# Kernel tuning notes

Measured on AMD Instinct MI355X. Metric: run time of the kernel, lower is better.

Reference implementation:

```python
"""Bidirectional hybrid encoder trunk: DEPTH interleaved layers.

Even layers use 2-D neighbourhood attention over the (ROWS x GRID_W) token grid.
Odd layers use a multi-scale centred pooling mixer (PoolFormer style).
Every layer is followed by a SwiGLU FFN and a gated per-layer input embedding
(Gemma-3n style). Pre-RMSNorm, plain residual adds, one final RMSNorm.

Inputs:  x (BATCH, SEQ, D_MODEL) float32, p (DEPTH, BATCH, SEQ, PLE_DIM) float32,
         plus per-layer parameters.
Output:  (BATCH, SEQ, D_MODEL)
"""
import jax, jax.numpy as jnp
from jax import lax

D_MODEL = 2048
BATCH = 4
SEQ = 2048
DEPTH = 4

GRID_W = 64
N_HEADS = 64
HEAD_DIM = D_MODEL // N_HEADS
WIN_H = 8
WIN_W = 16
POOL_WINDOWS = (2, 4, 8, 16)
N_GROUPS = len(POOL_WINDOWS)
GROUP_CH = D_MODEL // N_GROUPS
D_FF = ((8 * D_MODEL + 3 * 256 - 1) // (3 * 256)) * 256
PLE_DIM = 256
N_MIXERS = 2
N_ATTN = (DEPTH + 1) // 2
N_POOL = DEPTH // 2
RMS_EPS = 1e-6


def rms_norm(x, g):
    xf = x.astype(jnp.float32)
    y = xf * lax.rsqrt(jnp.mean(xf * xf, axis=-1, keepdims=True) + RMS_EPS)
    return (y * g.astype(jnp.float32)).astype(x.dtype)


def neighbourhood_attention(h, w_qkv, b_qkv, w_o, rpb):
    """2-D neighbourhood attention; h (B, S, D), rpb (H, 2*WIN_H-1, 2*WIN_W-1)."""
    B, S, _ = h.shape
    rows = S // GRID_W
    kh = min(WIN_H, rows)
    qkv = (h @ w_qkv + b_qkv).reshape(B, S, 3, N_HEADS, HEAD_DIM)
    q = qkv[:, :, 0] * (HEAD_DIM ** -0.5)
    k = qkv[:, :, 1]
    v = qkv[:, :, 2]

    qc = jnp.arange(GRID_W)[:, None]
    kc = jnp.arange(GRID_W)[None, :]
    c_start = jnp.clip(qc - WIN_W // 2, 0, GRID_W - WIN_W)
    col_mask = (kc >= c_start) & (kc < c_start + WIN_W)
    dc_idx = jnp.clip(kc - qc, -(WIN_W - 1), WIN_W - 1) + (WIN_W - 1)
    mask = jnp.broadcast_to(col_mask[:, None, :], (GRID_W, kh, GRID_W)).reshape(GRID_W, kh * GRID_W)
    neg = jnp.finfo(jnp.float32).min

    def row_block(r):
        r_start = jnp.clip(r - kh // 2, 0, rows - kh)
        qb = lax.dynamic_slice_in_dim(q, r * GRID_W, GRID_W, axis=1)
        kb = lax.dynamic_slice_in_dim(k, r_start * GRID_W, kh * GRID_W, axis=1)
        vb = lax.dynamic_slice_in_dim(v, r_start * GRID_W, kh * GRID_W, axis=1)
        dr_idx = r_start + jnp.arange(kh) - r + (WIN_H - 1)
        bias = rpb[:, dr_idx[None, :, None], dc_idx[:, None, :]]
        bias = bias.reshape(N_HEADS, GRID_W, kh * GRID_W).astype(jnp.float32)
        s = jnp.einsum('bqhd,bkhd->bhqk', qb, kb).astype(jnp.float32) + bias[None]
        s = jnp.where(mask[None, None], s, neg)
        pr = jax.nn.softmax(s, axis=-1).astype(vb.dtype)
        return jnp.einsum('bhqk,bkhd->bqhd', pr, vb)

    o = lax.map(row_block, jnp.arange(rows))
    o = jnp.transpose(o, (1, 0, 2, 3, 4)).reshape(B, S, N_HEADS * HEAD_DIM)
    return o @ w_o


def multiscale_pool(h, w_pool, scale):
    """Centred mean pooling (windows 2/4/8/16 per channel group) minus identity,
    per-group linear map, per-channel scale. h (B, S, D)."""
    B, S, D = h.shape
    hf = h.astype(jnp.float32)
    csum = jnp.concatenate([jnp.zeros((B, 1, D), jnp.float32), lax.cumsum(hf, axis=1)], axis=1)
    csum = csum.reshape(B, S + 1, N_GROUPS, GROUP_CH)
    t = jnp.arange(S)
    means = []
    for g, w in enumerate(POOL_WINDOWS):
        lo = jnp.clip(t - w // 2, 0, S)
        hi = jnp.clip(t + w - w // 2, 0, S)
        cnt = (hi - lo).astype(jnp.float32)
        cg = csum[:, :, g]
        seg = jnp.take(cg, hi, axis=1) - jnp.take(cg, lo, axis=1)
        means.append(seg / cnt[None, :, None])
    pooled = jnp.stack(means, axis=2)
    mixed = (pooled - hf.reshape(B, S, N_GROUPS, GROUP_CH)).astype(h.dtype)
    out = jnp.einsum('bsgc,gce->bsge', mixed, w_pool).reshape(B, S, D)
    return out * scale


def swiglu(h, w_gate, w_up, w_down):
    return (jax.nn.silu(h @ w_gate) * (h @ w_up)) @ w_down


def setup_inputs(seed: int = 0) -> dict:
    key = jax.random.key(seed)
    ks = jax.random.split(key, 24)
    f32 = jnp.float32
    nrm = lambda k, shape, s: jax.random.normal(k, shape, f32) * s
    gain = lambda k, shape: 1.0 + 0.01 * jax.random.normal(k, shape, f32)
    return {
        "x": nrm(ks[0], (BATCH, SEQ, D_MODEL), 1.0),
        "p": nrm(ks[1], (DEPTH, BATCH, SEQ, PLE_DIM), 1.0),
        "attn_norm_g": gain(ks[2], (N_ATTN, D_MODEL)),
        "w_qkv": nrm(ks[3], (N_ATTN, D_MODEL, 3 * D_MODEL), D_MODEL ** -0.5),
        "b_qkv": nrm(ks[4], (N_ATTN, 3 * D_MODEL), 0.01),
        "w_o": nrm(ks[5], (N_ATTN, D_MODEL, D_MODEL), D_MODEL ** -0.5),
        "rpb": nrm(ks[6], (N_ATTN, N_HEADS, 2 * WIN_H - 1, 2 * WIN_W - 1), 0.1),
        "pool_norm_g": gain(ks[7], (N_POOL, D_MODEL)),
        "w_pool": nrm(ks[8], (N_POOL, N_GROUPS, GROUP_CH, GROUP_CH), GROUP_CH ** -0.5),
        "pool_scale": 1.0 + 0.1 * jax.random.normal(ks[9], (N_POOL, D_MODEL), f32),
        "ffn_norm_g": gain(ks[10], (DEPTH, D_MODEL)),
        "w_gate": nrm(ks[11], (DEPTH, D_MODEL, D_FF), D_MODEL ** -0.5),
        "w_up": nrm(ks[12], (DEPTH, D_MODEL, D_FF), D_MODEL ** -0.5),
        "w_down": nrm(ks[13], (DEPTH, D_FF, D_MODEL), D_FF ** -0.5),
        "ple_norm_g": gain(ks[14], (DEPTH, D_MODEL)),
        "w_ple_gate": nrm(ks[15], (DEPTH, D_MODEL, D_MODEL), D_MODEL ** -0.5),
        "b_ple_gate": nrm(ks[16], (DEPTH, D_MODEL), 0.01),
        "w_ple_proj": nrm(ks[17], (DEPTH, PLE_DIM, D_MODEL), PLE_DIM ** -0.5),
        "final_norm_g": gain(ks[18], (D_MODEL,)),
    }


def reference(x, p, attn_norm_g, w_qkv, b_qkv, w_o, rpb, pool_norm_g, w_pool, pool_scale,
              ffn_norm_g, w_gate, w_up, w_down, ple_norm_g, w_ple_gate, b_ple_gate,
              w_ple_proj, final_norm_g):
    for i in range(DEPTH):
        j = i // N_MIXERS
        if i % N_MIXERS == 0:
            x = x + neighbourhood_attention(rms_norm(x, attn_norm_g[j]), w_qkv[j], b_qkv[j], w_o[j], rpb[j])
        else:
            x = x + multiscale_pool(rms_norm(x, pool_norm_g[j]), w_pool[j], pool_scale[j])
        x = x + swiglu(rms_norm(x, ffn_norm_g[i]), w_gate[i], w_up[i], w_down[i])
        gate = jax.nn.sigmoid(rms_norm(x, ple_norm_g[i]) @ w_ple_gate[i] + b_ple_gate[i])
        x = x + (p[i] @ w_ple_proj[i]) * gate
    return rms_norm(x, final_norm_g)
```

## Files before the change

### kernel.hip

```cpp
#include <hip/hip_runtime.h>
#include <hip/hip_cooperative_groups.h>
#include <cstdio>
#include <cstdint>
namespace cg = cooperative_groups;

#define LAS __attribute__((address_space(3)))
typedef unsigned short bf16_t;
typedef short bf16x8 __attribute__((ext_vector_type(8)));
typedef float f32x4 __attribute__((ext_vector_type(4)));
typedef unsigned u32x4 __attribute__((ext_vector_type(4)));
typedef unsigned u32x2 __attribute__((ext_vector_type(2)));

constexpr int D = 2048, NTOK = 8192, SEQ = 2048, DFF = 5632, PLE = 256, NH = 64, HD = 32, DEPTH = 4;
constexpr float RMS_EPS = 1e-6f;
constexpr float LOG2E = 1.4426950408889634f;
constexpr float QSCALE = 0.17677669529663687f * LOG2E;

constexpr size_t MiB = 1u << 20;
constexpr size_t WS_WQK = 0;
constexpr size_t WS_WV = WS_WQK + 32 * MiB;
constexpr size_t WS_WO = WS_WV + 16 * MiB;
constexpr size_t WS_WPOOL = WS_WO + 16 * MiB;
constexpr size_t WS_WGU = WS_WPOOL + 4 * MiB;
constexpr size_t WS_WD = WS_WGU + 176 * MiB;
constexpr size_t WS_WPG = WS_WD + 88 * MiB;
constexpr size_t WS_WPP = WS_WPG + 32 * MiB;
constexpr size_t WS_PB = WS_WPP + 4 * MiB;
constexpr size_t WS_X = WS_PB + 16 * MiB;
constexpr size_t WS_H = WS_X + 64 * MiB;
constexpr size_t WS_QK = WS_H + 32 * MiB;
constexpr size_t WS_VT = WS_QK + 64 * MiB;
constexpr size_t WS_ACT = WS_QK;
constexpr size_t WS_O = WS_VT + 32 * MiB;
constexpr size_t WS_PP = WS_O + 32 * MiB;
constexpr size_t WS_SSQ = WS_PP + 32 * MiB;
constexpr size_t WS_H2 = WS_SSQ + 1 * MiB;
constexpr size_t WS_BAR = WS_H2 + 32 * MiB;
constexpr size_t WS_END = WS_BAR + 1 * MiB;

constexpr int NWAVES = 8;
constexpr int LDS_BYTES = 147456;

namespace pg8 {
constexpr int BM = 256, BK = 64, HALF = 128, HTB = HALF * BK * 2, NXCD = 8, WGM = 8;

__host__ __device__ __forceinline__ int lds_byte(int r, int c) { const int st = (r >> 4) * 2 + (c >> 5), rr = r & 15, cc = c & 31, ob = rr * 64 + cc * 2; return st * 1024 + (ob ^ (((ob >> 9) & 1) << 5)); }
__host__ __device__ __forceinline__ void stage_rc(int b, int& R, int& C) { const int st = b / 1024, sb = b % 1024, swz = sb ^ (((sb >> 9) & 1) << 5); R = (st >> 1) * 16 + swz / 64; C = (st & 1) * 32 + (swz % 64) / 2; }
__host__ __device__ __forceinline__ int perm32(int rho) { const int n = rho >> 4, i = rho & 15; return 8 * (i >> 2) + 4 * n + (i & 3); }

struct Unit { int pm, pn; };
struct Gemm { const bf16_t* A; const bf16_t* Bt; int M, N, K, lda, agrp_shift, agrp_cols; };

struct StaticOrder {
    int nM, nN, nwg, G, c;
    __device__ void init(int M, int N, int G_, int c_) { asm volatile("" : "+s"(c_)); nM = M / BM; nN = N / BM; nwg = nM * nN; G = G_; c = c_; }
    __device__ bool next(int i, Unit& u) const {
        const long L = (long)i * G + c; if (L >= nwg) return false;
        int wgid = (int)L; { const int q = nwg / NXCD, r = nwg % NXCD, xcd = wgid % NXCD, off = wgid / NXCD; wgid = (xcd < r ? xcd * (q + 1) : r * (q + 1) + (xcd - r) * q) + off; }
        const int nig = WGM * nN, gid = wgid / nig, fm = gid * WGM, gsz = (nM - fm) < WGM ? (nM - fm) : WGM;
        u.pm = fm + ((wgid % nig) % gsz); u.pn = (wgid % nig) / gsz; return true;
    }
};

__device__ __forceinline__ unsigned cvt_pk_bf16(float lo, float hi) { unsigned r; asm("v_cvt_pk_bf16_f32 %0, %1, %2" : "=v"(r) : "v"(lo), "v"(hi)); return r; }
__device__ __forceinline__ float bf_lo(unsigned w) { return __builtin_bit_cast(float, w << 16); }
__device__ __forceinline__ float bf_hi(unsigned w) { return __builtin_bit_cast(float, w & 0xffff0000u); }

typedef f32x4 Acc[2][2][4][2];

__device__ __forceinline__ float rms_r(float ssq) { return 1.f / sqrtf(ssq * (1.f / D) + RMS_EPS); }
__device__ __forceinline__ void ssq_add(float* p, float v) { __hip_atomic_fetch_add(p, v, __ATOMIC_RELAXED, __HIP_MEMORY_SCOPE_AGENT); }

struct EpiBf16 {
    bf16_t* O; int ldc; const float* bias; const float* ssq; int nscale_tiles; float bscale;
    __device__ __forceinline__ void operator()(const Acc& acc, const Unit& u, int wr, int wc, int fr, int fq) const {
        const int row0 = u.pm * BM + wr * 64 + fr, col0 = u.pn * BM + wc * 32 + 8 * fq;
        const float bs = (u.pn < nscale_tiles) ? bscale : 1.f;
        f32x4 bv[2][2];
#pragma unroll
        for (int bj = 0; bj < 2; ++bj)
#pragma unroll
            for (int n = 0; n < 2; ++n) bv[bj][n] = bias ? *(const f32x4*)(bias + col0 + bj * HALF + 4 * n) * bs : (f32x4){0.f, 0.f, 0.f, 0.f};
        float rrv[8];
#pragma unroll
        for (int q = 0; q < 8; ++q) rrv[q] = ssq ? ssq[row0 + (q >> 2) * HALF + (q & 3) * 16] : 0.f;
#pragma unroll
        for (int ai = 0; ai < 2; ++ai)
#pragma unroll
            for (int m = 0; m < 4; ++m) {
                const int row = row0 + ai * HALF + m * 16;
                const float rr = ssq ? rms_r(rrv[ai * 4 + m]) : 1.f;
                bf16_t* rowp = O + (size_t)row * ldc + col0;
#pragma unroll
                for (int bj = 0; bj < 2; ++bj) {
                    const f32x4 v0 = acc[ai][bj][m][0] * rr + bv[bj][0], v1 = acc[ai][bj][m][1] * rr + bv[bj][1];
                    u32x4 w; w.x = cvt_pk_bf16(v0[0], v0[1]); w.y = cvt_pk_bf16(v0[2], v0[3]); w.z = cvt_pk_bf16(v1[0], v1[1]); w.w = cvt_pk_bf16(v1[2], v1[3]);
                    *(u32x4*)(rowp + bj * HALF) = w;
                }
            }
    }
};

struct EpiVT {
    bf16_t* O; const float* bias; const float* ssq;
    __device__ __forceinline__ void operator()(const Acc& acc, const Unit& u, int wr, int wc, int fr, int fq) const {
        const int row0 = u.pm * BM + wr * 64 + fr, col0 = u.pn * BM + wc * 32 + 8 * fq;
        f32x4 rv[2][2];
#pragma unroll
        for (int bj = 0; bj < 2; ++bj)
#pragma unroll
            for (int n = 0; n < 2; ++n) { const f32x4 s = *(const f32x4*)(ssq + col0 + bj * HALF + 4 * n); rv[bj][n] = (f32x4){rms_r(s[0]), rms_r(s[1]), rms_r(s[2]), rms_r(s[3])}; }
        float brv[8];
#pragma unroll
        for (int q = 0; q < 8; ++q) brv[q] = bias[row0 + (q >> 2) * HALF + (q & 3) * 16];
#pragma unroll
        for (int ai = 0; ai < 2; ++ai)
#pragma unroll
            for (int m = 0; m < 4; ++m) {
                const int row = row0 + ai * HALF + m * 16;
                const float br = brv[ai * 4 + m];
                bf16_t* rowp = O + (size_t)row * NTOK + col0;
#pragma unroll
                for (int bj = 0; bj < 2; ++bj) {
                    const f32x4 v0 = acc[ai][bj][m][0] * rv[bj][0] + br, v1 = acc[ai][bj][m][1] * rv[bj][1] + br;
                    u32x4 w; w.x = cvt_pk_bf16(v0[0], v0[1]); w.y = cvt_pk_bf16(v0[2], v0[3]); w.z = cvt_pk_bf16(v1[0], v1[1]); w.w = cvt_pk_bf16(v1[2], v1[3]);
                    *(u32x4*)(rowp + bj * HALF) = w;
                }
            }
    }
};

struct EpiResid {
    const float* xin; float* xout; bf16_t* xb; float* ssq_out;
    __device__ __forceinline__ void operator()(Acc& acc, const Unit& u, int wr, int wc, int fr, int fq) const {
        const int row0 = u.pm * BM + wr * 64 + fr, col0 = u.pn * BM + wc * 32 + 8 * fq;
        const size_t base = (size_t)row0 * D + col0;
        f32x4 xv[2][2][2];
        float ssv[8];
#define ER_LOAD(ai, mp) _Pragma("unroll") for (int mm = 0; mm < 2; ++mm) _Pragma("unroll") for (int bj = 0; bj < 2; ++bj) { const size_t off = base + (size_t)((ai) * HALF + (2 * (mp) + mm) * 16) * D + bj * HALF; \
            xv[mm][bj][0] = *(const f32x4*)(xin + off); xv[mm][bj][1] = *(const f32x4*)(xin + off + 4); }
#define ER_ADD(ai, mp) _Pragma("unroll") for (int mm = 0; mm < 2; ++mm) _Pragma("unroll") for (int bj = 0; bj < 2; ++bj) { acc[ai][bj][2 * (mp) + mm][0] += xv[mm][bj][0]; acc[ai][bj][2 * (mp) + mm][1] += xv[mm][bj][1]; }
#define ER_STORE(ai, mp) _Pragma("unroll") for (int mm = 0; mm < 2; ++mm) { float ss = 0.f; _Pragma("unroll") for (int bj = 0; bj < 2; ++bj) { const size_t off = base + (size_t)((ai) * HALF + (2 * (mp) + mm) * 16) * D + bj * HALF; \
            const f32x4 x0 = acc[ai][bj][2 * (mp) + mm][0], x1 = acc[ai][bj][2 * (mp) + mm][1]; \
            *(f32x4*)(xout + off) = x0; *(f32x4*)(xout + off + 4) = x1; \
            u32x4 w; w.x = cvt_pk_bf16(x0[0], x0[1]); w.y = cvt_pk_bf16(x0[2], x0[3]); w.z = cvt_pk_bf16(x1[0], x1[1]); w.w = cvt_pk_bf16(x1[2], x1[3]); \
            *(u32x4*)(xb + off) = w; \
            ss += (x0[0] * x0[0] + x0[1] * x0[1]) + (x0[2] * x0[2] + x0[3] * x0[3]) + (x1[0] * x1[0] + x1[1] * x1[1]) + (x1[2] * x1[2] + x1[3] * x1[3]); } \
            ssv[(ai) * 4 + 2 * (mp) + mm] = ss; }
        ER_LOAD(0, 0); ER_ADD(0, 0); ER_LOAD(0, 1); ER_STORE(0, 0); ER_ADD(0, 1); ER_LOAD(1, 0); ER_STORE(0, 1); ER_ADD(1, 0); ER_LOAD(1, 1); ER_STORE(1, 0); ER_ADD(1, 1); ER_STORE(1, 1);
#undef ER_LOAD
#undef ER_ADD
#undef ER_STORE
#pragma unroll
        for (int q = 0; q < 8; ++q) { ssv[q] += __shfl_xor(ssv[q], 16); }
#pragma unroll
        for (int q = 0; q < 8; ++q) { ssv[q] += __shfl_xor(ssv[q], 32); }
        if (fq == 0) {
#pragma unroll
            for (int q = 0; q < 8; ++q) ssq_add(ssq_out + row0 + (q >> 2) * HALF + (q & 3) * 16, ssv[q]);
        }
    }
};

struct EpiGU {
    bf16_t* O; const float* ssq;
    __device__ __forceinline__ void operator()(const Acc& acc, const Unit& u, int wr, int wc, int fr, int fq) const {
        const int row0 = u.pm * BM + wr * 64 + fr, col0 = u.pn * HALF + wc * 32 + 8 * fq;
        float rrv[8];
#pragma unroll
        for (int q = 0; q < 8; ++q) rrv[q] = ssq[row0 + (q >> 2) * HALF + (q & 3) * 16];
#pragma unroll
        for (int ai = 0; ai < 2; ++ai)
#pragma unroll
            for (int m = 0; m < 4; ++m) {
                const int row = row0 + ai * HALF + m * 16;
                const float rr = rms_r(rrv[ai * 4 + m]);
                float r[8];
#pragma unroll
                for (int n = 0; n < 2; ++n)
#pragma unroll
                    for (int j = 0; j < 4; ++j) {
                        const float g = acc[ai][0][m][n][j] * rr, up = acc[ai][1][m][n][j] * rr;
                        r[n * 4 + j] = g * __builtin_amdgcn_rcpf(1.f + __builtin_amdgcn_exp2f(-g * LOG2E)) * up;
                    }
                u32x4 w; w.x = cvt_pk_bf16(r[0], r[1]); w.y = cvt_pk_bf16(r[2], r[3]); w.z = cvt_pk_bf16(r[4], r[5]); w.w = cvt_pk_bf16(r[6], r[7]);
                *(u32x4*)(O + (size_t)row * DFF + col0) = w;
            }
    }
};

struct EpiPle {
    float* x; bf16_t* xb; const bf16_t* pp; const float* bias; const float* ssq_in; float* ssq_out;
    __device__ __forceinline__ void operator()(Acc& acc, const Unit& u, int wr, int wc, int fr, int fq) const {
        const int row0 = u.pm * BM + wr * 64 + fr, col0 = u.pn * BM + wc * 32 + 8 * fq;
        const size_t base = (size_t)row0 * D + col0;
        f32x4 bv[2][2];
#pragma unroll
        for (int bj = 0; bj < 2; ++bj)
#pragma unroll
            for (int n = 0; n < 2; ++n) bv[bj][n] = *(const f32x4*)(bias + col0 + bj * HALF + 4 * n);
        float rrv[8], ssv[8];
#pragma unroll
        for (int q = 0; q < 8; ++q) rrv[q] = ssq_in[row0 + (q >> 2) * HALF + (q & 3) * 16];
        f32x4 xv[2][2][2]; u32x4 pv[2][2];
#define EP_LOAD(ai, mp) _Pragma("unroll") for (int mm = 0; mm < 2; ++mm) _Pragma("unroll") for (int bj = 0; bj < 2; ++bj) { const size_t off = base + (size_t)((ai) * HALF + (2 * (mp) + mm) * 16) * D + bj * HALF; \
            xv[mm][bj][0] = *(const f32x4*)(x + off); xv[mm][bj][1] = *(const f32x4*)(x + off + 4); pv[mm][bj] = *(const u32x4*)(pp + off); }
#define EP_ADD(ai, mp) _Pragma("unroll") for (int mm = 0; mm < 2; ++mm) { const float rr = rms_r(rrv[(ai) * 4 + 2 * (mp) + mm]); _Pragma("unroll") for (int bj = 0; bj < 2; ++bj) { \
            const u32x4 pw = pv[mm][bj]; \
            const f32x4 p0 = {bf_lo(pw.x), bf_hi(pw.x), bf_lo(pw.y), bf_hi(pw.y)}, p1 = {bf_lo(pw.z), bf_hi(pw.z), bf_lo(pw.w), bf_hi(pw.w)}; \
            const f32x4 a0 = acc[ai][bj][2 * (mp) + mm][0] * rr + bv[bj][0], a1 = acc[ai][bj][2 * (mp) + mm][1] * rr + bv[bj][1]; \
            f32x4 x0 = xv[mm][bj][0], x1 = xv[mm][bj][1]; \
            _Pragma("unroll") for (int j = 0; j < 4; ++j) { \
                x0[j] += p0[j] * __builtin_amdgcn_rcpf(1.f + __builtin_amdgcn_exp2f(-a0[j] * LOG2E)); \
                x1[j] += p1[j] * __builtin_amdgcn_rcpf(1.f + __builtin_amdgcn_exp2f(-a1[j] * LOG2E)); } \
            acc[ai][bj][2 * (mp) + mm][0] = x0; acc[ai][bj][2 * (mp) + mm][1] = x1; } }
#define EP_STORE(ai, mp) _Pragma("unroll") for (int mm = 0; mm < 2; ++mm) { float ss = 0.f; _Pragma("unroll") for (int bj = 0; bj < 2; ++bj) { const size_t off = base + (size_t)((ai) * HALF + (2 * (mp) + mm) * 16) * D + bj * HALF; \
            const f32x4 x0 = acc[ai][bj][2 * (mp) + mm][0], x1 = acc[ai][bj][2 * (mp) + mm][1]; \
            *(f32x4*)(x + off) = x0; *(f32x4*)(x + off + 4) = x1; \
            u32x4 w; w.x = cvt_pk_bf16(x0[0], x0[1]); w.y = cvt_pk_bf16(x0[2], x0[3]); w.z = cvt_pk_bf16(x1[0], x1[1]); w.w = cvt_pk_bf16(x1[2], x1[3]); \
            *(u32x4*)(xb + off) = w; \
            ss += (x0[0] * x0[0] + x0[1] * x0[1]) + (x0[2] * x0[2] + x0[3] * x0[3]) + (x1[0] * x1[0] + x1[1] * x1[1]) + (x1[2] * x1[2] + x1[3] * x1[3]); } \
            ssv[(ai) * 4 + 2 * (mp) + mm] = ss; }
        EP_LOAD(0, 0); EP_ADD(0, 0); EP_LOAD(0, 1); EP_STORE(0, 0); EP_ADD(0, 1); EP_LOAD(1, 0); EP_STORE(0, 1); EP_ADD(1, 0); EP_LOAD(1, 1); EP_STORE(1, 0); EP_ADD(1, 1); EP_STORE(1, 1);
#undef EP_LOAD
#undef EP_ADD
#undef EP_STORE
#pragma unroll
        for (int q = 0; q < 8; ++q) { ssv[q] += __shfl_xor(ssv[q], 16); }
#pragma unroll
        for (int q = 0; q < 8; ++q) { ssv[q] += __shfl_xor(ssv[q], 32); }
        if (fq == 0) {
#pragma unroll
            for (int q = 0; q < 8; ++q) ssq_add(ssq_out + row0 + (q >> 2) * HALF + (q & 3) * 16, ssv[q]);
        }
    }
};

template <class Epi>
__device__ __forceinline__ void gemm_phase(LAS unsigned char* lds, const Gemm g, const StaticOrder& S, const Epi& E) {
    int tid = threadIdx.x; asm volatile("" : "+v"(tid));
    const int wid = __builtin_amdgcn_readfirstlane(tid >> 6), lane = tid & 63, wr = wid >> 2, wc = wid & 3, fr = lane & 15, fq = lane >> 4;
    const int K = g.K, nt = K / BK, lda = g.lda;
    unsigned voffA[2], voffB[2];
#pragma unroll
    for (int i = 0; i < 2; ++i) { int R, C; stage_rc(tid * 16 + i * 8192, R, C); const int Rb = (R & ~31) + perm32(R & 31);
        voffA[i] = (unsigned)(R * lda + C) * 2u; voffB[i] = (unsigned)(Rb * K + C) * 2u; }
    const size_t kstep = (size_t)(BK * 2);
    const size_t hstepA = (size_t)HALF * lda * 2, hstepB = (size_t)HALF * K * 2;
    const size_t tstepA = 2 * hstepA, tstepB = 2 * hstepB;
    const unsigned ldsw = (unsigned)wid * 1024u;
    const int aoff = lds_byte(wr * 64 + fr, fq * 8), boff = lds_byte(wc * 32 + fr, fq * 8);
#define PG8_SA(b, h) (((b) * 2 + (h)) * HTB)
#define PG8_SB(b, h) ((4 + (b) * 2 + (h)) * HTB)
#define PG8_STAGE(bufoff, gbase, voff) do { _Pragma("unroll") for (int _i = 0; _i < 2; ++_i) \
        __builtin_amdgcn_global_load_lds((const unsigned*)((const char*)(gbase) + (voff)[_i]), (LAS unsigned*)(lds + (bufoff) + ldsw + _i * 8192), 16, 0, 0); } while (0)
#define PG8_LDA(dst, b, h) do { _Pragma("unroll") for (int m = 0; m < 4; ++m) _Pragma("unroll") for (int k = 0; k < 2; ++k) dst[m][k] = *(const LAS bf16x8*)(lds + PG8_SA(b, h) + aoff + m * 2048 + k * 1024); } while (0)
#define PG8_LDB(dst, b, h) do { _Pragma("unroll") for (int n = 0; n < 2; ++n) _Pragma("unroll") for (int k = 0; k < 2; ++k) dst[n][k] = *(const LAS bf16x8*)(lds + PG8_SB(b, h) + boff + n * 2048 + k * 1024); } while (0)
#define PG8_MMA(ai, bj, At, Bt) do { __builtin_amdgcn_s_setprio(1); _Pragma("unroll") for (int m = 0; m < 4; ++m) _Pragma("unroll") for (int n = 0; n < 2; ++n) _Pragma("unroll") for (int k = 0; k < 2; ++k) \
        acc[ai][bj][m][n] = __builtin_amdgcn_mfma_f32_16x16x32_bf16(Bt[n][k], At[m][k], acc[ai][bj][m][n], 0, 0, 0); __builtin_amdgcn_s_setprio(0); } while (0)
#define PG8_WAIT_V(n) asm volatile("s_waitcnt vmcnt(" #n ")" ::: "memory")
#define PG8_WAIT_L(n) asm volatile("s_waitcnt lgkmcnt(" #n ")" ::: "memory")
#define PG8_BAR __builtin_amdgcn_s_barrier()
#define PG8_SCHED __builtin_amdgcn_sched_barrier(0)
#define PG8_AOFF(u) ((size_t)(u).pm * tstepA + (size_t)(((u).pn >> g.agrp_shift) * g.agrp_cols) * 2)
    Unit cur, nxt; int ui = 0;
    if (!S.next(0, cur)) return;
    f32x4 acc[2][2][4][2];
#pragma unroll
    for (int a = 0; a < 2; ++a)
#pragma unroll
        for (int b = 0; b < 2; ++b)
#pragma unroll
            for (int m = 0; m < 4; ++m)
#pragma unroll
                for (int n = 0; n < 2; ++n) acc[a][b][m][n] = (f32x4){0.f, 0.f, 0.f, 0.f};
    bf16x8 At[4][2], B0[2][2], B1[2][2];
    const char* cA = (const char*)g.A + PG8_AOFF(cur); const char* cB = (const char*)g.Bt + (size_t)cur.pn * tstepB;
    PG8_STAGE(PG8_SB(0, 0), cB, voffB); PG8_STAGE(PG8_SB(0, 1), cB + hstepB, voffB); PG8_STAGE(PG8_SA(0, 0), cA, voffA); PG8_STAGE(PG8_SA(0, 1), cA + hstepA, voffA);
    if (wr == 1) PG8_BAR;
    PG8_WAIT_V(2); PG8_BAR;
    PG8_STAGE(PG8_SB(1, 0), cB + kstep, voffB); PG8_STAGE(PG8_SA(1, 0), cA + kstep, voffA); PG8_STAGE(PG8_SB(1, 1), cB + hstepB + kstep, voffB);
    PG8_WAIT_V(6); PG8_BAR;
    for (;;) {
        const bool has_next = S.next(ui + 1, nxt);
        const char* nA = has_next ? (const char*)g.A + PG8_AOFF(nxt) : cA; const char* nB = has_next ? (const char*)g.Bt + (size_t)nxt.pn * tstepB : cB;
        for (int t = 0; t < nt; t += 2) {
            const bool last = (t == nt - 2);
            const char* a1 = cA + (size_t)(t + 1) * kstep;
            const char* a2 = last ? nA : cA + (size_t)(t + 2) * kstep; const char* b2 = last ? nB : cB + (size_t)(t + 2) * kstep;
            const char* a3 = a2 + kstep; const char* b3 = b2 + kstep;
            PG8_LDB(B0, 0, 0); PG8_LDB(B1, 0, 1); PG8_SCHED; PG8_LDA(At, 0, 0); PG8_STAGE(PG8_SA(1, 1), a1 + hstepA, voffA);
            PG8_WAIT_V(8); PG8_WAIT_L(0); PG8_BAR; PG8_MMA(0, 0, At, B0); PG8_MMA(0, 1, At, B1); PG8_BAR; PG8_SCHED;
            PG8_LDA(At, 0, 1); PG8_STAGE(PG8_SB(0, 0), b2, voffB); PG8_STAGE(PG8_SB(0, 1), b2 + hstepB, voffB); PG8_STAGE(PG8_SA(0, 0), a2, voffA);
            PG8_WAIT_V(8); PG8_WAIT_L(0); PG8_BAR; PG8_MMA(1, 0, At, B0); PG8_MMA(1, 1, At, B1); PG8_BAR; PG8_SCHED;
            PG8_LDB(B0, 1, 0); PG8_LDB(B1, 1, 1); PG8_SCHED; PG8_LDA(At, 1, 0); PG8_STAGE(PG8_SA(0, 1), a2 + hstepA, voffA);
            PG8_WAIT_V(8); PG8_WAIT_L(0); PG8_BAR; PG8_MMA(0, 0, At, B0); PG8_MMA(0, 1, At, B1); PG8_BAR; PG8_SCHED;
            PG8_LDA(At, 1, 1); PG8_STAGE(PG8_SB(1, 0), b3, voffB); PG8_STAGE(PG8_SB(1, 1), b3 + hstepB, voffB); PG8_STAGE(PG8_SA(1, 0), a3, voffA);
            PG8_WAIT_V(8); PG8_WAIT_L(0); PG8_BAR; PG8_MMA(1, 0, At, B0); PG8_MMA(1, 1, At, B1); PG8_BAR; PG8_SCHED;
        }
        if (wr == 0) PG8_BAR;
        E(acc, cur, wr, wc, fr, fq);
        if (!has_next) break;
#pragma unroll
        for (int a = 0; a < 2; ++a)
#pragma unroll
            for (int b = 0; b < 2; ++b)
#pragma unroll
                for (int m = 0; m < 4; ++m)
#pragma unroll
                    for (int n = 0; n < 2; ++n) acc[a][b][m][n] = (f32x4){0.f, 0.f, 0.f, 0.f};
        cur = nxt; cA = nA; cB = nB; ++ui;
        if (wr == 1) PG8_BAR;
    }
    PG8_WAIT_V(0);
    PG8_BAR;
#undef PG8_SA
#undef PG8_SB
#undef PG8_STAGE
#undef PG8_LDA
#undef PG8_LDB
#undef PG8_MMA
#undef PG8_WAIT_V
#undef PG8_WAIT_L
#undef PG8_BAR
#undef PG8_SCHED
#undef PG8_AOFF
}
}

using pg8::cvt_pk_bf16;

__device__ __forceinline__ float wave_sum(float v) {
#pragma unroll
    for (int o = 1; o < 64; o <<= 1) v += __shfl_xor(v, o);
    return v;
}

__device__ __forceinline__ void conv_item(const float* __restrict__ W, int N, bf16_t* __restrict__ WT, int ldk, int mode, int row_off, int n_lo, int nblk,
                                          const float* __restrict__ sn, const float* __restrict__ gk, float sc, LAS float* scr, int item, int lane) {
    const int kb = item / nblk, nb = item % nblk, k0 = 64 * kb, n0 = n_lo + 32 * nb;
    const float s = sc * (sn ? sn[n0 + (lane & 31)] : 1.f);
    const float* wp = W + (size_t)(k0 + (lane >> 5)) * N + n0 + (lane & 31);
    float v[32];
#pragma unroll
    for (int i = 0; i < 32; ++i) v[i] = __builtin_nontemporal_load(wp + (size_t)(2 * i) * N);
#pragma unroll
    for (int i = 0; i < 32; ++i) scr[(2 * i + (lane >> 5)) * 33 + (lane & 31)] = v[i] * s;
    asm volatile("s_waitcnt lgkmcnt(0)" ::: "memory");
    const int c = lane & 7;
    f32x4 g0 = {1.f, 1.f, 1.f, 1.f}, g1 = g0;
    if (gk) { g0 = *(const f32x4*)(gk + k0 + 8 * c); g1 = *(const f32x4*)(gk + k0 + 8 * c + 4); }
    const int nn0 = n0 - n_lo;
    const int drow0 = (mode == 0) ? row_off + nn0 : 256 * (nn0 >> 7) + 128 * (mode - 1) + (nn0 & 127);
#pragma unroll
    for (int j = 0; j < 4; ++j) { const int n = (lane >> 3) + 8 * j; const LAS float* sp = scr + (8 * c) * 33 + n;
        u32x4 o; o.x = cvt_pk_bf16(sp[0 * 33] * g0[0], sp[1 * 33] * g0[1]); o.y = cvt_pk_bf16(sp[2 * 33] * g0[2], sp[3 * 33] * g0[3]);
        o.z = cvt_pk_bf16(sp[4 * 33] * g1[0], sp[5 * 33] * g1[1]); o.w = cvt_pk_bf16(sp[6 * 33] * g1[2], sp[7 * 33] * g1[3]);
        *(u32x4*)(WT + (size_t)(drow0 + n) * ldk + k0 + 8 * c) = o; }
    asm volatile("s_waitcnt lgkmcnt(0)" ::: "memory");
}
__device__ __forceinline__ void conv_mat(const float* W, int K, int N, bf16_t* WT, int mode, int row_off, int n_lo, int n_hi, const float* sn, const float* gk, float sc,
                                         LAS float* scr, int& rot, int gw, int NGW, int lane) {
    const int nblk = (n_hi - n_lo) >> 5, nitems = (K >> 6) * nblk;
    int it = gw - rot; if (it < 0) it += NGW;
    for (; it < nitems; it += NGW) conv_item(W, N, WT, K, mode, row_off, n_lo, nblk, sn, gk, sc, scr, it, lane);
    rot = (rot + nitems) % NGW;
}

__device__ __forceinline__ void xb_ssq_phase(const float* __restrict__ x, bf16_t* __restrict__ xb, float* __restrict__ ssq, int gw, int NGW, int lane) {
    for (int m = gw; m < NTOK; m += NGW) {
        const f32x4* xr = (const f32x4*)(x + (size_t)m * D) + lane;
        f32x4 v[8]; float s = 0.f;
#pragma unroll
        for (int j = 0; j < 8; ++j) { v[j] = xr[64 * j]; s += (v[j].x * v[j].x + v[j].y * v[j].y) + (v[j].z * v[j].z + v[j].w * v[j].w); }
        s = wave_sum(s);
        u32x2* o8 = (u32x2*)(xb + (size_t)m * D) + lane;
#pragma unroll
        for (int j = 0; j < 8; ++j) { u32x2 w; w.x = cvt_pk_bf16(v[j].x, v[j].y); w.y = cvt_pk_bf16(v[j].z, v[j].w); o8[64 * j] = w; }
        if (lane == 0) ssq[m] = s;
    }
}
__device__ __forceinline__ void final_norm_phase(const float* __restrict__ x, const float* __restrict__ ssq, const float* __restrict__ g, float* __restrict__ out, int gtid, int nthr) {
    for (int idx = gtid; idx < NTOK * (D / 4); idx += nthr) {
        const int row = idx >> 9, c4 = idx & 511;
        const float r = pg8::rms_r(ssq[row]);
        ((f32x4*)out)[idx] = ((const f32x4*)x)[idx] * r * ((const f32x4*)g)[c4];
    }
}

__device__ __forceinline__ void poolmix_phase(const bf16_t* __restrict__ XB, const float* __restrict__ ssq, const float* __restrict__ g, bf16_t* __restrict__ MX, int gtid, int nthr) {
    for (int idx = gtid; idx < NTOK * (D / 8); idx += nthr) {
        const int tg = idx >> 8, ch = (idx & 255) * 8, grp = ch >> 9, w = 2 << grp;
        const int t = tg & (SEQ - 1);
        const int lo = max(t - (w >> 1), 0), hi = min(t + w - (w >> 1), SEQ);
        float a[8];
#pragma unroll
        for (int e = 0; e < 8; ++e) a[e] = 0.f;
        const bf16_t* base = XB + (size_t)(tg - t) * D + ch;
        const float* sb = ssq + (tg - t);
        for (int tt = lo; tt < hi; ++tt) {
            const u32x4 v = *(const u32x4*)(base + (size_t)tt * D);
            const float r = pg8::rms_r(sb[tt]);
            a[0] += pg8::bf_lo(v.x) * r; a[1] += pg8::bf_hi(v.x) * r; a[2] += pg8::bf_lo(v.y) * r; a[3] += pg8::bf_hi(v.y) * r;
            a[4] += pg8::bf_lo(v.z) * r; a[5] += pg8::bf_hi(v.z) * r; a[6] += pg8::bf_lo(v.w) * r; a[7] += pg8::bf_hi(v.w) * r;
        }
        const float inv = 1.f / (float)(hi - lo), rs = pg8::rms_r(sb[t]);
        const u32x4 sv = *(const u32x4*)(base + (size_t)t * D);
        const f32x4 g0 = *(const f32x4*)(g + ch), g1 = *(const f32x4*)(g + ch + 4);
        u32x4 o;
        o.x = cvt_pk_bf16((a[0] * inv - pg8::bf_lo(sv.x) * rs) * g0[0], (a[1] * inv - pg8::bf_hi(sv.x) * rs) * g0[1]);
        o.y = cvt_pk_bf16((a[2] * inv - pg8::bf_lo(sv.y) * rs) * g0[2], (a[3] * inv - pg8::bf_hi(sv.y) * rs) * g0[3]);
        o.z = cvt_pk_bf16((a[4] * inv - pg8::bf_lo(sv.z) * rs) * g1[0], (a[5] * inv - pg8::bf_hi(sv.z) * rs) * g1[1]);
        o.w = cvt_pk_bf16((a[6] * inv - pg8::bf_lo(sv.w) * rs) * g1[2], (a[7] * inv - pg8::bf_hi(sv.w) * rs) * g1[3]);
        *(u32x4*)(MX + (size_t)tg * D + ch) = o;
    }
}

__device__ __forceinline__ f32x4 mfma16(bf16x8 a, bf16x8 b, f32x4 c) { return __builtin_amdgcn_mfma_f32_16x16x32_bf16(a, b, c, 0, 0, 0); }

constexpr int AT_K = 0, AT_V = 61440, AT_B = 122880, AT_BCOPY = 3840 + 64;

__device__ __forceinline__ void attn_qblock(const bf16_t* __restrict__ QK, bf16_t* __restrict__ O, LAS unsigned char* lds,
                                            size_t tok0, int r, int r_start, int il0, int j, int h, int ql, int fq) {
    const int cs = (j == 0) ? 0 : (j == 1) ? 8 : (j == 2) ? 24 : 32;
    const int qc = 16 * j + ql;
    const int c_start = min(max(qc - 8, 0), 48);
    const size_t qtok = tok0 + (size_t)r * 64 + qc;
    const bf16x8 qf = *(const bf16x8*)(QK + qtok * 4096 + h * 32 + fq * 8);
    const int t = cs + 8 * (ql >> 2) + (ql & 3);
    const LAS unsigned char* kp = lds + AT_K + (il0 * 64 + t) * 64 + ((fq ^ ((t >> 3) & 3)) * 16);
    const int x0 = cs + 8 * fq - qc + 31;
    const LAS unsigned char* bp = lds + AT_B + (x0 & 3) * AT_BCOPY + ((r_start - r + 7) * 64 + (x0 & ~3)) * 4;
    const LAS unsigned char* vp = lds + AT_V + (il0 * 32 + ql) * 128 + ((((cs >> 3) + fq) ^ ((ql >> 1) & 7)) * 16);
    const int kc0 = cs + 8 * fq - c_start;
    f32x4 sx[8], sy[8];
#pragma unroll
    for (int i = 0; i < 8; ++i) {
        const bf16x8 kx = *(const LAS bf16x8*)(kp + i * 4096), ky = *(const LAS bf16x8*)(kp + i * 4096 + 256);
        const f32x4 z = {0.f, 0.f, 0.f, 0.f};
        sx[i] = mfma16(kx, qf, z); sy[i] = mfma16(ky, qf, z);
    }
    float mx = -INFINITY;
#pragma unroll
    for (int i = 0; i < 8; ++i) {
        const f32x4 b0 = *(const LAS f32x4*)(bp + i * 256), b1 = *(const LAS f32x4*)(bp + i * 256 + 16);
#pragma unroll
        for (int e = 0; e < 4; ++e) {
            const float v = ((unsigned)(kc0 + e) < 16u) ? sx[i][e] + b0[e] : -INFINITY;
            const float w = ((unsigned)(kc0 + e + 4) < 16u) ? sy[i][e] + b1[e] : -INFINITY;
            sx[i][e] = v; sy[i][e] = w; mx = fmaxf(mx, fmaxf(v, w));
        }
    }
    mx = fmaxf(mx, __shfl_xor(mx, 16)); mx = fmaxf(mx, __shfl_xor(mx, 32));
    float l = 0.f;
    f32x4 o0 = {0.f, 0.f, 0.f, 0.f}, o1 = {0.f, 0.f, 0.f, 0.f};
#pragma unroll
    for (int i = 0; i < 8; ++i) {
        float p[8];
#pragma unroll
        for (int e = 0; e < 4; ++e) { p[e] = __builtin_amdgcn_exp2f(sx[i][e] - mx); p[e + 4] = __builtin_amdgcn_exp2f(sy[i][e] - mx); }
        l += ((p[0] + p[1]) + (p[2] + p[3])) + ((p[4] + p[5]) + (p[6] + p[7]));
        u32x4 pw; pw.x = cvt_pk_bf16(p[0], p[1]); pw.y = cvt_pk_bf16(p[2], p[3]); pw.z = cvt_pk_bf16(p[4], p[5]); pw.w = cvt_pk_bf16(p[6], p[7]);
        const bf16x8 pf = __builtin_bit_cast(bf16x8, pw);
        const bf16x8 v0 = *(const LAS bf16x8*)(vp + i * 4096), v1 = *(const LAS bf16x8*)(vp + i * 4096 + 2048);
        o0 = mfma16(v0, pf, o0); o1 = mfma16(v1, pf, o1);
    }
    l += __shfl_xor(l, 16); l += __shfl_xor(l, 32);
    const float inv = 1.f / l;
    bf16_t* op = O + qtok * D + h * 32 + 4 * fq;
    u32x2 w0, w1;
    w0.x = cvt_pk_bf16(o0[0] * inv, o0[1] * inv); w0.y = cvt_pk_bf16(o0[2] * inv, o0[3] * inv);
    w1.x = cvt_pk_bf16(o1[0] * inv, o1[1] * inv); w1.y = cvt_pk_bf16(o1[2] * inv, o1[3] * inv);
    *(u32x2*)op = w0; *(u32x2*)(op + 16) = w1;
}

__device__ __forceinline__ void attn_phase(const bf16_t* __restrict__ QK, const bf16_t* __restrict__ VT, const float* __restrict__ rpb, bf16_t* O, LAS unsigned char* lds, int tid, int wave, int lane) {
    const int ql = lane & 15, fq = lane >> 4;
    for (int u = blockIdx.x; u < 1024; u += gridDim.x) {
        const int h = (u & 7) * 8 + ((u >> 3) & 7), rg = (u >> 6) & 3, b = u >> 8;
        const int r_lo = min(max(8 * rg - 4, 0), 24), r_hi = min(max(8 * rg + 3, 0), 24) + 7, nrows = r_hi - r_lo + 1;
        const size_t tok0 = (size_t)b * SEQ;
        {
            const bf16_t* src = QK + (tok0 + (size_t)r_lo * 64) * 4096 + 2048 + h * 32;
            for (int idx = tid; idx < nrows * 256; idx += NWAVES * 64) {
                const int it = idx >> 2, ch = idx & 3, tt = it & 63;
                const u32x4 v = *(const u32x4*)(src + (size_t)it * 4096 + ch * 8);
                *(LAS u32x4*)(lds + AT_K + it * 64 + ((ch ^ ((tt >> 3) & 3)) * 16)) = v;
            }
        }
        {
            const int d = tid >> 4;
            const bf16_t* src = VT + (size_t)(h * 32 + d) * NTOK + tok0 + (size_t)r_lo * 64;
            for (int ic = tid & 15; ic < nrows * 8; ic += 16) {
                const u32x4 v = *(const u32x4*)(src + ic * 8);
                *(LAS u32x4*)(lds + AT_V + ((ic >> 3) * 32 + d) * 128 + (((ic & 7) ^ ((d >> 1) & 7)) * 16)) = v;
            }
        }
        for (int idx = tid; idx < 4 * 960; idx += NWAVES * 64) {
            const int c = idx / 960, rem = idx - c * 960, dr = rem >> 6, x = rem & 63, xi = x - 16 + c;
            *(LAS float*)(lds + AT_B + c * AT_BCOPY + rem * 4) = (xi >= 0 && xi < 31) ? rpb[(h * 15 + dr) * 31 + xi] * LOG2E : 0.f;
        }
        __syncthreads();
        {
            const int r = 8 * rg + wave, r_start = min(max(r - 4, 0), 24), il0 = r_start - r_lo;
#pragma unroll 1
            for (int j = 0; j < 4; ++j) attn_qblock(QK, O, lds, tok0, r, r_start, il0, j, h, ql, fq);
        }
        __syncthreads();
    }
}

#define XB_TMO      128
#define XB_XCNT(j)  (256  + 64 * (j))
#define XB_XSUB(j)  (1280 + 64 * (j))
#define XB_XGEN(j)  (2304 + 64 * (j))
#define XB_TOP      3328
#define XB_TOPGEN   3392
#define XCD_BAR_WORDS 3456
#define XB_SPIN_CAP (1u << 22)
__device__ __forceinline__ unsigned xb_ld(unsigned* p)              { return __hip_atomic_load(p, __ATOMIC_RELAXED, __HIP_MEMORY_SCOPE_AGENT); }
__device__ __forceinline__ unsigned xb_add(unsigned* p, unsigned v) { return __hip_atomic_fetch_add(p, v, __ATOMIC_RELAXED, __HIP_MEMORY_SCOPE_AGENT); }
__device__ __forceinline__ unsigned xb_xcc_id() { return (unsigned)__builtin_amdgcn_s_getreg((3 << 11) | 20) & 0xFu; }
#define XB_SPIN(cond, bar) do { unsigned _sp = 0; while (cond) { __builtin_amdgcn_s_sleep(1); \
    if ((++_sp & 255u) == 0u) { if (xb_ld(&(bar)[XB_TMO])) break; if (_sp > XB_SPIN_CAP) { atomicAdd(&(bar)[XB_TMO], 1u); break; } } } } while (0)
struct XcdBarrier { unsigned* bar; unsigned x; volatile LAS unsigned* st; };
__device__ __forceinline__ void xcd_barrier_complete(unsigned* bar, unsigned x, unsigned& nloc, unsigned& nx) {
    const unsigned G = gridDim.x * gridDim.y * gridDim.z;
    unsigned sum, cnt, mine, sp = 0u;
    for (;;) {
        sum = 0u; cnt = 0u; mine = 0u;
#pragma unroll
        for (unsigned j = 0; j < 16; ++j) { const unsigned c = xb_ld(&bar[XB_XCNT(j)]); sum += c; cnt += (c > 0u) ? 1u : 0u; mine = (j == x) ? c : mine; }
        if (sum == G) break;
        __builtin_amdgcn_s_sleep(1);
        if ((++sp & 255u) == 0u) { if (xb_ld(&bar[XB_TMO])) break; if (sp > XB_SPIN_CAP) { atomicAdd(&bar[XB_TMO], 1u); break; } }
    }
    nloc = mine > 0u ? mine : 1u; nx = cnt > 0u ? cnt : 1u;
}
__device__ __forceinline__ void xcd_barrier(const XcdBarrier& b) {
    asm volatile("s_waitcnt vmcnt(0)" ::: "memory");
    __syncthreads();
    if (threadIdx.x == 0) {
        unsigned* bar = b.bar;
        __builtin_amdgcn_s_waitcnt(0);
        unsigned nloc = b.st[0], nx = b.st[1];
        if (nloc == 0u) { xcd_barrier_complete(bar, b.x, nloc, nx); b.st[0] = nloc; b.st[1] = nx; }
        const unsigned old = xb_add(&bar[XB_XSUB(b.x)], 1u);
        const unsigned gen = old / nloc;
        if (old + 1u == (gen + 1u) * nloc) {
            __builtin_amdgcn_fence(__ATOMIC_RELEASE, "agent");
            asm volatile("s_waitcnt vmcnt(0)" ::: "memory");
            const unsigned og = xb_add(&bar[XB_TOP], 1u);
            const unsigned tg = og / nx;
            if (og + 1u == (tg + 1u) * nx) xb_add(&bar[XB_TOPGEN], 1u);
            else XB_SPIN(xb_ld(&bar[XB_TOPGEN]) == tg, bar);
            __builtin_amdgcn_fence(__ATOMIC_ACQUIRE, "agent");
            xb_add(&bar[XB_XGEN(b.x)], 1u);
            asm volatile("s_waitcnt vmcnt(0)" ::: "memory");
        } else {
            XB_SPIN(xb_ld(&bar[XB_XGEN(b.x)]) == gen, bar);
            __builtin_amdgcn_fence(__ATOMIC_ACQUIRE, "agent");
            asm volatile("s_waitcnt vmcnt(0)" ::: "memory");
        }
    }
    __syncthreads();
}

struct Args { const float* in[19]; float* out; unsigned char* ws; };

typedef const __attribute__((address_space(4))) Args* ArgsP;
__device__ __forceinline__ ArgsP get_args() { ArgsP p = (ArgsP)__builtin_amdgcn_kernarg_segment_ptr(); asm volatile("" : "+s"(p)); return p; }
#define WSP(off) ((bf16_t*)(A->ws + (off)))

__global__ void __launch_bounds__(NWAVES * 64, 2) fwd_megakernel(Args args_unused) {
    extern __shared__ __attribute__((aligned(16))) unsigned char lds_raw[];
    LAS unsigned char* lds = (LAS unsigned char*)lds_raw;
    cg::grid_group grid = cg::this_grid();
    const int G = gridDim.x;
    volatile LAS unsigned* bar_st = (volatile LAS unsigned*)(lds + LDS_BYTES - 16);
    if (threadIdx.x == 0) { bar_st[0] = 0u; bar_st[1] = 0u; }
    __syncthreads();
#define GRID_BAR() do { ArgsP A_ = get_args(); XcdBarrier b_; b_.bar = (unsigned*)(A_->ws + WS_BAR); b_.x = xb_xcc_id(); b_.st = bar_st; xcd_barrier(b_); } while (0)
#define IDS() int tid_ = threadIdx.x; asm volatile("" : "+v"(tid_)); const int lane = tid_ & 63, wave = __builtin_amdgcn_readfirstlane(tid_ >> 6); \
    const int gw = blockIdx.x * NWAVES + wave, NGW = gridDim.x * NWAVES, gtid = blockIdx.x * (NWAVES * 64) + tid_, nthr = gridDim.x * NWAVES * 64; (void)lane; (void)gw; (void)NGW; (void)gtid; (void)nthr;

    {
        ArgsP A = get_args(); IDS();
        LAS float* scr = (LAS float*)(lds + wave * 16384);
        int rot = 0;
#pragma unroll 1
        for (int j = 0; j < 2; ++j) {
            const float* wq = A->in[3] + (size_t)j * D * 3 * D; const float* ga = A->in[2] + j * D;
            conv_mat(wq, D, 3 * D, WSP(WS_WQK) + (size_t)j * 4096 * D, 0, 0, 0, 2048, nullptr, ga, QSCALE, scr, rot, gw, NGW, lane);
            conv_mat(wq, D, 3 * D, WSP(WS_WQK) + (size_t)j * 4096 * D, 0, 2048, 2048, 4096, nullptr, ga, 1.f, scr, rot, gw, NGW, lane);
            conv_mat(wq, D, 3 * D, WSP(WS_WV) + (size_t)j * D * D, 0, 0, 4096, 6144, nullptr, ga, 1.f, scr, rot, gw, NGW, lane);
            conv_mat(A->in[5] + (size_t)j * D * D, D, D, WSP(WS_WO) + (size_t)j * D * D, 0, 0, 0, D, nullptr, nullptr, 1.f, scr, rot, gw, NGW, lane);
#pragma unroll 1
            for (int gI = 0; gI < 4; ++gI)
                conv_mat(A->in[8] + ((size_t)j * 4 + gI) * 512 * 512, 512, 512, WSP(WS_WPOOL) + (size_t)j * D * 512, 0, gI * 512, 0, 512, A->in[9] + j * D + gI * 512, nullptr, 1.f, scr, rot, gw, NGW, lane);
        }
#pragma unroll 1
        for (int i = 0; i < DEPTH; ++i) {
            bf16_t* wgu_t = WSP(WS_WGU) + (size_t)i * 2 * DFF * D;
            conv_mat(A->in[11] + (size_t)i * D * DFF, D, DFF, wgu_t, 1, 0, 0, DFF, nullptr, A->in[10] + i * D, 1.f, scr, rot, gw, NGW, lane);
            conv_mat(A->in[12] + (size_t)i * D * DFF, D, DFF, wgu_t, 2, 0, 0, DFF, nullptr, A->in[10] + i * D, 1.f, scr, rot, gw, NGW, lane);
            conv_mat(A->in[13] + (size_t)i * DFF * D, DFF, D, WSP(WS_WD) + (size_t)i * D * DFF, 0, 0, 0, D, nullptr, nullptr, 1.f, scr, rot, gw, NGW, lane);
            conv_mat(A->in[15] + (size_t)i * D * D, D, D, WSP(WS_WPG) + (size_t)i * D * D, 0, 0, 0, D, nullptr, A->in[14] + i * D, 1.f, scr, rot, gw, NGW, lane);
            conv_mat(A->in[17] + (size_t)i * PLE * D, PLE, D, WSP(WS_WPP) + (size_t)i * D * PLE, 0, 0, 0, D, nullptr, nullptr, 1.f, scr, rot, gw, NGW, lane);
        }
        const f32x4* p4 = (const f32x4*)A->in[1]; u32x2* pb = (u32x2*)WSP(WS_PB);
        for (int idx = gtid; idx < DEPTH * NTOK * PLE / 4; idx += nthr) {
            const f32x4 v = p4[idx]; u32x2 w; w.x = cvt_pk_bf16(v.x, v.y); w.y = cvt_pk_bf16(v.z, v.w); pb[idx] = w;
        }
        float* ssq = (float*)(A->ws + WS_SSQ);
        for (int idx = gtid; idx < 12 * NTOK; idx += nthr) ssq[NTOK + idx] = 0.f;
        if (blockIdx.x == 0) for (int idx = tid_; idx < XCD_BAR_WORDS; idx += NWAVES * 64) ((unsigned*)(A->ws + WS_BAR))[idx] = 0u;
        xb_ssq_phase(A->in[0], WSP(WS_H), ssq, gw, NGW, lane);
    }
    grid.sync();
    { ArgsP A = get_args(); if (threadIdx.x == 0) (void)xb_add((unsigned*)(A->ws + WS_BAR) + XB_XCNT(xb_xcc_id()), 1u); }

#define SSQ(n) ((float*)(A->ws + WS_SSQ) + (size_t)(n) * NTOK)
#define XBCUR WSP((i & 1) ? WS_H2 : WS_H)
#define XBNXT WSP((i & 1) ? WS_H : WS_H2)
#pragma unroll 1
    for (int i = 0; i < DEPTH; ++i) {
        const int j = i >> 1;
        if ((i & 1) == 0) {
            {
                ArgsP A = get_args();
                pg8::StaticOrder S; S.init(NTOK, 4096, G, (int)blockIdx.x);
                pg8::Gemm g{XBCUR, WSP(WS_WQK) + (size_t)j * 4096 * D, NTOK, 4096, D, D, 0, 0};
                pg8::EpiBf16 E{WSP(WS_QK), 4096, A->in[4] + j * 3 * D, SSQ(3 * i), 8, QSCALE};
                pg8::gemm_phase(lds, g, S, E);
            }
            {
                ArgsP A = get_args();
                pg8::StaticOrder S; S.init(D, NTOK, G, (int)blockIdx.x);
                pg8::Gemm g{WSP(WS_WV) + (size_t)j * D * D, XBCUR, D, NTOK, D, D, 0, 0};
                pg8::EpiVT E{WSP(WS_VT), A->in[4] + j * 3 * D + 4096, SSQ(3 * i)};
                pg8::gemm_phase(lds, g, S, E);
            }
            GRID_BAR();
            { ArgsP A = get_args(); IDS(); attn_phase(WSP(WS_QK), WSP(WS_VT), A->in[6] + (size_t)j * NH * 15 * 31, WSP(WS_O), lds, tid_, wave, lane); }
            GRID_BAR();
            {
                ArgsP A = get_args();
                pg8::StaticOrder S; S.init(NTOK, D, G, (int)blockIdx.x);
                pg8::Gemm g{WSP(WS_O), WSP(WS_WO) + (size_t)j * D * D, NTOK, D, D, D, 0, 0};
                pg8::EpiResid E{i == 0 ? A->in[0] : (const float*)(A->ws + WS_X), (float*)(A->ws + WS_X), XBCUR, SSQ(3 * i + 1)};
                pg8::gemm_phase(lds, g, S, E);
            }
            GRID_BAR();
        } else {
            { ArgsP A = get_args(); IDS(); poolmix_phase(XBCUR, SSQ(3 * i), A->in[7] + j * D, WSP(WS_O), gtid, nthr); }
            GRID_BAR();
            {
                ArgsP A = get_args();
                pg8::StaticOrder S; S.init(NTOK, D, G, (int)blockIdx.x);
                pg8::Gemm g{WSP(WS_O), WSP(WS_WPOOL) + (size_t)j * D * 512, NTOK, D, 512, D, 1, 512};
                pg8::EpiResid E{(const float*)(A->ws + WS_X), (float*)(A->ws + WS_X), XBCUR, SSQ(3 * i + 1)};
                pg8::gemm_phase(lds, g, S, E);
            }
            GRID_BAR();
        }
        {
            ArgsP A = get_args();
            pg8::StaticOrder S; S.init(NTOK, 2 * DFF, G, (int)blockIdx.x);
            pg8::Gemm g{XBCUR, WSP(WS_WGU) + (size_t)i * 2 * DFF * D, NTOK, 2 * DFF, D, D, 0, 0};
            pg8::EpiGU E{WSP(WS_ACT), SSQ(3 * i + 1)};
            pg8::gemm_phase(lds, g, S, E);
        }
        {
            ArgsP A = get_args();
            pg8::StaticOrder S; S.init(NTOK, D, G, (int)blockIdx.x);
            pg8::Gemm g{WSP(WS_PB) + (size_t)i * NTOK * PLE, WSP(WS_WPP) + (size_t)i * D * PLE, NTOK, D, PLE, PLE, 0, 0};
            pg8::EpiBf16 E{WSP(WS_PP), D, nullptr, nullptr, 0, 1.f};
            pg8::gemm_phase(lds, g, S, E);
        }
        GRID_BAR();
        {
            ArgsP A = get_args();
            pg8::StaticOrder S; S.init(NTOK, D, G, (int)blockIdx.x);
            pg8::Gemm g{WSP(WS_ACT), WSP(WS_WD) + (size_t)i * D * DFF, NTOK, D, DFF, DFF, 0, 0};
            pg8::EpiResid E{(const float*)(A->ws + WS_X), (float*)(A->ws + WS_X), XBCUR, SSQ(3 * i + 2)};
            pg8::gemm_phase(lds, g, S, E);
        }
        GRID_BAR();
        {
            ArgsP A = get_args();
            pg8::StaticOrder S; S.init(NTOK, D, G, (int)blockIdx.x);
            pg8::Gemm g{XBCUR, WSP(WS_WPG) + (size_t)i * D * D, NTOK, D, D, D, 0, 0};
            pg8::EpiPle E{(float*)(A->ws + WS_X), XBNXT, WSP(WS_PP), A->in[16] + i * D, SSQ(3 * i + 2), SSQ(3 * i + 3)};
            pg8::gemm_phase(lds, g, S, E);
        }
        GRID_BAR();
    }
    { ArgsP A = get_args(); IDS(); final_norm_phase((const float*)(A->ws + WS_X), SSQ(12), A->in[18], A->out, gtid, nthr); }
}

extern "C" void kernel_launch(void* const* d_in, const int* in_sizes, int n_in, void* d_out, int out_size, void* d_ws, size_t ws_size, hipStream_t stream) {
    static int grid = 0;
    if (grid == 0) {
        if (n_in != 19 || out_size != NTOK * D || ws_size < WS_END) { fprintf(stderr, "kernel_launch: unexpected shapes (n_in %d, out %d, ws %zu < %zu)\n", n_in, out_size, ws_size, (size_t)WS_END); grid = -1; return; }
        int dev = 0, cus = 0, per_cu = 0;
        hipGetDevice(&dev);
        hipDeviceGetAttribute(&cus, hipDeviceAttributeMultiprocessorCount, dev);
        if (hipFuncSetAttribute((const void*)fwd_megakernel, hipFuncAttributeMaxDynamicSharedMemorySize, LDS_BYTES) != hipSuccess) { fprintf(stderr, "kernel_launch: hipFuncSetAttribute failed\n"); grid = -1; return; }
        if (hipOccupancyMaxActiveBlocksPerMultiprocessor(&per_cu, (const void*)fwd_megakernel, NWAVES * 64, LDS_BYTES) != hipSuccess || per_cu < 1) { fprintf(stderr, "kernel_launch: occupancy query failed (%d)\n", per_cu); (void)hipGetLastError(); per_cu = 1; }
        grid = cus * per_cu;
    }
    if (grid < 0) return;
    Args a{};
    for (int i = 0; i < 19; ++i) a.in[i] = (const float*)d_in[i];
    a.out = (float*)d_out; a.ws = (unsigned char*)d_ws;
    void* kargs[] = {&a};
    hipError_t e = hipLaunchCooperativeKernel((const void*)fwd_megakernel, dim3(grid), dim3(NWAVES * 64), kargs, LDS_BYTES, stream);
    if (e != hipSuccess) fprintf(stderr, "cooperative launch failed: %s (grid %d)\n", hipGetErrorString(e), grid);
}
```

Baseline: 3.672 ms.

## Store residual stream only in fp16 and use f16 MFMA where it reads it

Drops the fp32 residual copy and keeps the running activation only as a single fp16 buffer. Residual epilogues now read and write that buffer instead of fp32 x plus a bf16 copy. GEMMs whose A operand is the fp16 activation switch to f16 MFMA, with the matching weights converted to fp16. This cuts epilogue memory traffic per layer, at the cost of accumulating the residual in half precision, which risks precision loss and overflow. Thread id is now derived from mbcnt plus the wave index.

```diff
diff --git a/kernel.hip b/kernel.hip
--- a/kernel.hip
+++ b/kernel.hip
@@ -41,6 +41,8 @@
 constexpr int NWAVES = 8;
 constexpr int LDS_BYTES = 147456;
 
+__device__ __forceinline__ int tid_now(int wave_s) { int l; asm volatile("v_mbcnt_lo_u32_b32 %0, -1, 0\n\tv_mbcnt_hi_u32_b32 %0, -1, %0" : "=v"(l)); return wave_s * 64 + l; }
+
 namespace pg8 {
 constexpr int BM = 256, BK = 64, HALF = 128, HTB = HALF * BK * 2, NXCD = 8, WGM = 8;
 
@@ -65,6 +67,11 @@
 __device__ __forceinline__ unsigned cvt_pk_bf16(float lo, float hi) { unsigned r; asm("v_cvt_pk_bf16_f32 %0, %1, %2" : "=v"(r) : "v"(lo), "v"(hi)); return r; }
 __device__ __forceinline__ float bf_lo(unsigned w) { return __builtin_bit_cast(float, w << 16); }
 __device__ __forceinline__ float bf_hi(unsigned w) { return __builtin_bit_cast(float, w & 0xffff0000u); }
+typedef _Float16 h16x2 __attribute__((ext_vector_type(2)));
+typedef _Float16 h16x8 __attribute__((ext_vector_type(8)));
+__device__ __forceinline__ unsigned cvt_pk_f16(float lo, float hi) { const h16x2 v = {(_Float16)lo, (_Float16)hi}; return __builtin_bit_cast(unsigned, v); }
+__device__ __forceinline__ float h_lo(unsigned w) { return (float)__builtin_bit_cast(_Float16, (unsigned short)(w & 0xffffu)); }
+__device__ __forceinline__ float h_hi(unsigned w) { return (float)__builtin_bit_cast(_Float16, (unsigned short)(w >> 16)); }
 
 typedef f32x4 Acc[2][2][4][2];
 
@@ -131,23 +138,22 @@
 };
 
 struct EpiResid {
-    const float* xin; float* xout; bf16_t* xb; float* ssq_out;
+    bf16_t* x16; float* ssq_out;
     __device__ __forceinline__ void operator()(Acc& acc, const Unit& u, int wr, int wc, int fr, int fq) const {
         const int row0 = u.pm * BM + wr * 64 + fr, col0 = u.pn * BM + wc * 32 + 8 * fq;
         const size_t base = (size_t)row0 * D + col0;
-        f32x4 xv[2][2][2];
+        u32x4 xv[4][2];
         float ssv[8];
-#define ER_LOAD(ai, mp) _Pragma("unroll") for (int mm = 0; mm < 2; ++mm) _Pragma("unroll") for (int bj = 0; bj < 2; ++bj) { const size_t off = base + (size_t)((ai) * HALF + (2 * (mp) + mm) * 16) * D + bj * HALF; \
-            xv[mm][bj][0] = *(const f32x4*)(xin + off); xv[mm][bj][1] = *(const f32x4*)(xin + off + 4); }
-#define ER_ADD(ai, mp) _Pragma("unroll") for (int mm = 0; mm < 2; ++mm) _Pragma("unroll") for (int bj = 0; bj < 2; ++bj) { acc[ai][bj][2 * (mp) + mm][0] += xv[mm][bj][0]; acc[ai][bj][2 * (mp) + mm][1] += xv[mm][bj][1]; }
-#define ER_STORE(ai, mp) _Pragma("unroll") for (int mm = 0; mm < 2; ++mm) { float ss = 0.f; _Pragma("unroll") for (int bj = 0; bj < 2; ++bj) { const size_t off = base + (size_t)((ai) * HALF + (2 * (mp) + mm) * 16) * D + bj * HALF; \
-            const f32x4 x0 = acc[ai][bj][2 * (mp) + mm][0], x1 = acc[ai][bj][2 * (mp) + mm][1]; \
-            *(f32x4*)(xout + off) = x0; *(f32x4*)(xout + off + 4) = x1; \
-            u32x4 w; w.x = cvt_pk_bf16(x0[0], x0[1]); w.y = cvt_pk_bf16(x0[2], x0[3]); w.z = cvt_pk_bf16(x1[0], x1[1]); w.w = cvt_pk_bf16(x1[2], x1[3]); \
-            *(u32x4*)(xb + off) = w; \
+#define ER_LOAD(ai) _Pragma("unroll") for (int m = 0; m < 4; ++m) _Pragma("unroll") for (int bj = 0; bj < 2; ++bj) xv[m][bj] = *(const u32x4*)(x16 + base + (size_t)((ai) * HALF + m * 16) * D + bj * HALF);
+#define ER_ADD(ai) _Pragma("unroll") for (int m = 0; m < 4; ++m) _Pragma("unroll") for (int bj = 0; bj < 2; ++bj) { const u32x4 w = xv[m][bj]; \
+            acc[ai][bj][m][0] += (f32x4){h_lo(w.x), h_hi(w.x), h_lo(w.y), h_hi(w.y)}; acc[ai][bj][m][1] += (f32x4){h_lo(w.z), h_hi(w.z), h_lo(w.w), h_hi(w.w)}; }
+#define ER_STORE(ai) _Pragma("unroll") for (int m = 0; m < 4; ++m) { float ss = 0.f; _Pragma("unroll") for (int bj = 0; bj < 2; ++bj) { \
+            const f32x4 x0 = acc[ai][bj][m][0], x1 = acc[ai][bj][m][1]; \
+            u32x4 w; w.x = cvt_pk_f16(x0[0], x0[1]); w.y = cvt_pk_f16(x0[2], x0[3]); w.z = cvt_pk_f16(x1[0], x1[1]); w.w = cvt_pk_f16(x1[2], x1[3]); \
+            *(u32x4*)(x16 + base + (size_t)((ai) * HALF + m * 16) * D + bj * HALF) = w; \
             ss += (x0[0] * x0[0] + x0[1] * x0[1]) + (x0[2] * x0[2] + x0[3] * x0[3]) + (x1[0] * x1[0] + x1[1] * x1[1]) + (x1[2] * x1[2] + x1[3] * x1[3]); } \
-            ssv[(ai) * 4 + 2 * (mp) + mm] = ss; }
-        ER_LOAD(0, 0); ER_ADD(0, 0); ER_LOAD(0, 1); ER_STORE(0, 0); ER_ADD(0, 1); ER_LOAD(1, 0); ER_STORE(0, 1); ER_ADD(1, 0); ER_LOAD(1, 1); ER_STORE(1, 0); ER_ADD(1, 1); ER_STORE(1, 1);
+            ssv[(ai) * 4 + m] = ss; }
+        ER_LOAD(0); ER_ADD(0); ER_LOAD(1); ER_STORE(0); ER_ADD(1); ER_STORE(1);
 #undef ER_LOAD
 #undef ER_ADD
 #undef ER_STORE
@@ -190,7 +196,7 @@
 };
 
 struct EpiPle {
-    float* x; bf16_t* xb; const bf16_t* pp; const float* bias; const float* ssq_in; float* ssq_out;
+    const bf16_t* xin16; bf16_t* xout16; const bf16_t* pp; const float* bias; const float* ssq_in; float* ssq_out;
     __device__ __forceinline__ void operator()(Acc& acc, const Unit& u, int wr, int wc, int fr, int fq) const {
         const int row0 = u.pm * BM + wr * 64 + fr, col0 = u.pn * BM + wc * 32 + 8 * fq;
         const size_t base = (size_t)row0 * D + col0;
@@ -202,25 +208,24 @@
         float rrv[8], ssv[8];
 #pragma unroll
         for (int q = 0; q < 8; ++q) rrv[q] = ssq_in[row0 + (q >> 2) * HALF + (q & 3) * 16];
-        f32x4 xv[2][2][2]; u32x4 pv[2][2];
+        u32x4 xv[2][2], pv[2][2];
 #define EP_LOAD(ai, mp) _Pragma("unroll") for (int mm = 0; mm < 2; ++mm) _Pragma("unroll") for (int bj = 0; bj < 2; ++bj) { const size_t off = base + (size_t)((ai) * HALF + (2 * (mp) + mm) * 16) * D + bj * HALF; \
-            xv[mm][bj][0] = *(const f32x4*)(x + off); xv[mm][bj][1] = *(const f32x4*)(x + off + 4); pv[mm][bj] = *(const u32x4*)(pp + off); }
-#define EP_ADD(ai, mp) _Pragma("unroll") for (int mm = 0; mm < 2; ++mm) { const float rr = rms_r(rrv[(ai) * 4 + 2 * (mp) + mm]); _Pragma("unroll") for (int bj = 0; bj < 2; ++bj) { \
-            const u32x4 pw = pv[mm][bj]; \
+            xv[mm][bj] = *(const u32x4*)(xin16 + off); pv[mm][bj] = *(const u32x4*)(pp + off); }
+#define EP_ADD(ai, mp) _Pragma("unroll") for (int mm = 0; mm < 2; ++mm) { const int m = 2 * (mp) + mm; const float rr = rms_r(rrv[(ai) * 4 + m]); _Pragma("unroll") for (int bj = 0; bj < 2; ++bj) { \
+            const u32x4 pw = pv[mm][bj], xw = xv[mm][bj]; \
             const f32x4 p0 = {bf_lo(pw.x), bf_hi(pw.x), bf_lo(pw.y), bf_hi(pw.y)}, p1 = {bf_lo(pw.z), bf_hi(pw.z), bf_lo(pw.w), bf_hi(pw.w)}; \
-            const f32x4 a0 = acc[ai][bj][2 * (mp) + mm][0] * rr + bv[bj][0], a1 = acc[ai][bj][2 * (mp) + mm][1] * rr + bv[bj][1]; \
-            f32x4 x0 = xv[mm][bj][0], x1 = xv[mm][bj][1]; \
+            const f32x4 a0 = acc[ai][bj][m][0] * rr + bv[bj][0], a1 = acc[ai][bj][m][1] * rr + bv[bj][1]; \
+            f32x4 x0 = {h_lo(xw.x), h_hi(xw.x), h_lo(xw.y), h_hi(xw.y)}, x1 = {h_lo(xw.z), h_hi(xw.z), h_lo(xw.w), h_hi(xw.w)}; \
             _Pragma("unroll") for (int j = 0; j < 4; ++j) { \
                 x0[j] += p0[j] * __builtin_amdgcn_rcpf(1.f + __builtin_amdgcn_exp2f(-a0[j] * LOG2E)); \
                 x1[j] += p1[j] * __builtin_amdgcn_rcpf(1.f + __builtin_amdgcn_exp2f(-a1[j] * LOG2E)); } \
-            acc[ai][bj][2 * (mp) + mm][0] = x0; acc[ai][bj][2 * (mp) + mm][1] = x1; } }
-#define EP_STORE(ai, mp) _Pragma("unroll") for (int mm = 0; mm < 2; ++mm) { float ss = 0.f; _Pragma("unroll") for (int bj = 0; bj < 2; ++bj) { const size_t off = base + (size_t)((ai) * HALF + (2 * (mp) + mm) * 16) * D + bj * HALF; \
-            const f32x4 x0 = acc[ai][bj][2 * (mp) + mm][0], x1 = acc[ai][bj][2 * (mp) + mm][1]; \
-            *(f32x4*)(x + off) = x0; *(f32x4*)(x + off + 4) = x1; \
-            u32x4 w; w.x = cvt_pk_bf16(x0[0], x0[1]); w.y = cvt_pk_bf16(x0[2], x0[3]); w.z = cvt_pk_bf16(x1[0], x1[1]); w.w = cvt_pk_bf16(x1[2], x1[3]); \
-            *(u32x4*)(xb + off) = w; \
+            acc[ai][bj][m][0] = x0; acc[ai][bj][m][1] = x1; } }
+#define EP_STORE(ai, mp) _Pragma("unroll") for (int mm = 0; mm < 2; ++mm) { const int m = 2 * (mp) + mm; float ss = 0.f; _Pragma("unroll") for (int bj = 0; bj < 2; ++bj) { \
+            const f32x4 x0 = acc[ai][bj][m][0], x1 = acc[ai][bj][m][1]; \
+            u32x4 w; w.x = cvt_pk_f16(x0[0], x0[1]); w.y = cvt_pk_f16(x0[2], x0[3]); w.z = cvt_pk_f16(x1[0], x1[1]); w.w = cvt_pk_f16(x1[2], x1[3]); \
+            *(u32x4*)(xout16 + base + (size_t)((ai) * HALF + m * 16) * D + bj * HALF) = w; \
             ss += (x0[0] * x0[0] + x0[1] * x0[1]) + (x0[2] * x0[2] + x0[3] * x0[3]) + (x1[0] * x1[0] + x1[1] * x1[1]) + (x1[2] * x1[2] + x1[3] * x1[3]); } \
-            ssv[(ai) * 4 + 2 * (mp) + mm] = ss; }
+            ssv[(ai) * 4 + m] = ss; }
         EP_LOAD(0, 0); EP_ADD(0, 0); EP_LOAD(0, 1); EP_STORE(0, 0); EP_ADD(0, 1); EP_LOAD(1, 0); EP_STORE(0, 1); EP_ADD(1, 0); EP_LOAD(1, 1); EP_STORE(1, 0); EP_ADD(1, 1); EP_STORE(1, 1);
 #undef EP_LOAD
 #undef EP_ADD
@@ -236,9 +241,9 @@
     }
 };
 
-template <class Epi>
-__device__ __forceinline__ void gemm_phase(LAS unsigned char* lds, const Gemm g, const StaticOrder& S, const Epi& E) {
-    int tid = threadIdx.x; asm volatile("" : "+v"(tid));
+template <bool F16, class Epi>
+__device__ __forceinline__ void gemm_phase(LAS unsigned char* lds, const Gemm g, const StaticOrder& S, const Epi& E, int wave_s) {
+    const int tid = tid_now(wave_s);
     const int wid = __builtin_amdgcn_readfirstlane(tid >> 6), lane = tid & 63, wr = wid >> 2, wc = wid & 3, fr = lane & 15, fq = lane >> 4;
     const int K = g.K, nt = K / BK, lda = g.lda;
     unsigned voffA[2], voffB[2];
@@ -257,7 +262,8 @@
 #define PG8_LDA(dst, b, h) do { _Pragma("unroll") for (int m = 0; m < 4; ++m) _Pragma("unroll") for (int k = 0; k < 2; ++k) dst[m][k] = *(const LAS bf16x8*)(lds + PG8_SA(b, h) + aoff + m * 2048 + k * 1024); } while (0)
 #define PG8_LDB(dst, b, h) do { _Pragma("unroll") for (int n = 0; n < 2; ++n) _Pragma("unroll") for (int k = 0; k < 2; ++k) dst[n][k] = *(const LAS bf16x8*)(lds + PG8_SB(b, h) + boff + n * 2048 + k * 1024); } while (0)
 #define PG8_MMA(ai, bj, At, Bt) do { __builtin_amdgcn_s_setprio(1); _Pragma("unroll") for (int m = 0; m < 4; ++m) _Pragma("unroll") for (int n = 0; n < 2; ++n) _Pragma("unroll") for (int k = 0; k < 2; ++k) \
-        acc[ai][bj][m][n] = __builtin_amdgcn_mfma_f32_16x16x32_bf16(Bt[n][k], At[m][k], acc[ai][bj][m][n], 0, 0, 0); __builtin_amdgcn_s_setprio(0); } while (0)
+        acc[ai][bj][m][n] = F16 ? __builtin_amdgcn_mfma_f32_16x16x32_f16(__builtin_bit_cast(h16x8, Bt[n][k]), __builtin_bit_cast(h16x8, At[m][k]), acc[ai][bj][m][n], 0, 0, 0) \
+                                : __builtin_amdgcn_mfma_f32_16x16x32_bf16(Bt[n][k], At[m][k], acc[ai][bj][m][n], 0, 0, 0); __builtin_amdgcn_s_setprio(0); } while (0)
 #define PG8_WAIT_V(n) asm volatile("s_waitcnt vmcnt(" #n ")" ::: "memory")
 #define PG8_WAIT_L(n) asm volatile("s_waitcnt lgkmcnt(" #n ")" ::: "memory")
 #define PG8_BAR __builtin_amdgcn_s_barrier()
@@ -337,7 +343,7 @@
 }
 
 __device__ __forceinline__ void conv_item(const float* __restrict__ W, int N, bf16_t* __restrict__ WT, int ldk, int mode, int row_off, int n_lo, int nblk,
-                                          const float* __restrict__ sn, const float* __restrict__ gk, float sc, LAS float* scr, int item, int lane) {
+                                          const float* __restrict__ sn, const float* __restrict__ gk, float sc, int f16, LAS float* scr, int item, int lane) {
     const int kb = item / nblk, nb = item % nblk, k0 = 64 * kb, n0 = n_lo + 32 * nb;
     const float s = sc * (sn ? sn[n0 + (lane & 31)] : 1.f);
     const float* wp = W + (size_t)(k0 + (lane >> 5)) * N + n0 + (lane & 31);
@@ -354,16 +360,18 @@
     const int drow0 = (mode == 0) ? row_off + nn0 : 256 * (nn0 >> 7) + 128 * (mode - 1) + (nn0 & 127);
 #pragma unroll
     for (int j = 0; j < 4; ++j) { const int n = (lane >> 3) + 8 * j; const LAS float* sp = scr + (8 * c) * 33 + n;
-        u32x4 o; o.x = cvt_pk_bf16(sp[0 * 33] * g0[0], sp[1 * 33] * g0[1]); o.y = cvt_pk_bf16(sp[2 * 33] * g0[2], sp[3 * 33] * g0[3]);
-        o.z = cvt_pk_bf16(sp[4 * 33] * g1[0], sp[5 * 33] * g1[1]); o.w = cvt_pk_bf16(sp[6 * 33] * g1[2], sp[7 * 33] * g1[3]);
+        const float e0 = sp[0 * 33] * g0[0], e1 = sp[1 * 33] * g0[1], e2 = sp[2 * 33] * g0[2], e3 = sp[3 * 33] * g0[3], e4 = sp[4 * 33] * g1[0], e5 = sp[5 * 33] * g1[1], e6 = sp[6 * 33] * g1[2], e7 = sp[7 * 33] * g1[3];
+        u32x4 o;
+        if (f16) { o.x = pg8::cvt_pk_f16(e0, e1); o.y = pg8::cvt_pk_f16(e2, e3); o.z = pg8::cvt_pk_f16(e4, e5); o.w = pg8::cvt_pk_f16(e6, e7); }
+        else { o.x = cvt_pk_bf16(e0, e1); o.y = cvt_pk_bf16(e2, e3); o.z = cvt_pk_bf16(e4, e5); o.w = cvt_pk_bf16(e6, e7); }
         *(u32x4*)(WT + (size_t)(drow0 + n) * ldk + k0 + 8 * c) = o; }
     asm volatile("s_waitcnt lgkmcnt(0)" ::: "memory");
 }
-__device__ __forceinline__ void conv_mat(const float* W, int K, int N, bf16_t* WT, int mode, int row_off, int n_lo, int n_hi, const float* sn, const float* gk, float sc,
+__device__ __forceinline__ void conv_mat(const float* W, int K, int N, bf16_t* WT, int mode, int row_off, int n_lo, int n_hi, const float* sn, const float* gk, float sc, int f16,
                                          LAS float* scr, int& rot, int gw, int NGW, int lane) {
     const int nblk = (n_hi - n_lo) >> 5, nitems = (K >> 6) * nblk;
     int it = gw - rot; if (it < 0) it += NGW;
-    for (; it < nitems; it += NGW) conv_item(W, N, WT, K, mode, row_off, n_lo, nblk, sn, gk, sc, scr, it, lane);
+    for (; it < nitems; it += NGW) conv_item(W, N, WT, K, mode, row_off, n_lo, nblk, sn, gk, sc, f16, scr, it, lane);
     rot = (rot + nitems) % NGW;
 }
 
@@ -376,15 +384,19 @@
         s = wave_sum(s);
         u32x2* o8 = (u32x2*)(xb + (size_t)m * D) + lane;
 #pragma unroll
-        for (int j = 0; j < 8; ++j) { u32x2 w; w.x = cvt_pk_bf16(v[j].x, v[j].y); w.y = cvt_pk_bf16(v[j].z, v[j].w); o8[64 * j] = w; }
+        for (int j = 0; j < 8; ++j) { u32x2 w; w.x = pg8::cvt_pk_f16(v[j].x, v[j].y); w.y = pg8::cvt_pk_f16(v[j].z, v[j].w); o8[64 * j] = w; }
         if (lane == 0) ssq[m] = s;
     }
 }
-__device__ __forceinline__ void final_norm_phase(const float* __restrict__ x, const float* __restrict__ ssq, const float* __restrict__ g, float* __restrict__ out, int gtid, int nthr) {
-    for (int idx = gtid; idx < NTOK * (D / 4); idx += nthr) {
-        const int row = idx >> 9, c4 = idx & 511;
+__device__ __forceinline__ void final_norm_phase(const bf16_t* __restrict__ x16, const float* __restrict__ ssq, const float* __restrict__ g, float* __restrict__ out, int gtid, int nthr) {
+    for (int idx = gtid; idx < NTOK * (D / 8); idx += nthr) {
+        const int row = idx >> 8, c8 = (idx & 255) * 8;
         const float r = pg8::rms_r(ssq[row]);
-        ((f32x4*)out)[idx] = ((const f32x4*)x)[idx] * r * ((const f32x4*)g)[c4];
+        const u32x4 w = ((const u32x4*)x16)[idx];
+        const f32x4 g0 = *(const f32x4*)(g + c8), g1 = *(const f32x4*)(g + c8 + 4);
+        f32x4* o = (f32x4*)(out + (size_t)row * D + c8);
+        o[0] = (f32x4){pg8::h_lo(w.x), pg8::h_hi(w.x), pg8::h_lo(w.y), pg8::h_hi(w.y)} * r * g0;
+        o[1] = (f32x4){pg8::h_lo(w.z), pg8::h_hi(w.z), pg8::h_lo(w.w), pg8::h_hi(w.w)} * r * g1;
     }
 }
 
@@ -401,17 +413,17 @@
         for (int tt = lo; tt < hi; ++tt) {
             const u32x4 v = *(const u32x4*)(base + (size_t)tt * D);
             const float r = pg8::rms_r(sb[tt]);
-            a[0] += pg8::bf_lo(v.x) * r; a[1] += pg8::bf_hi(v.x) * r; a[2] += pg8::bf_lo(v.y) * r; a[3] += pg8::bf_hi(v.y) * r;
-            a[4] += pg8::bf_lo(v.z) * r; a[5] += pg8::bf_hi(v.z) * r; a[6] += pg8::bf_lo(v.w) * r; a[7] += pg8::bf_hi(v.w) * r;
+            a[0] += pg8::h_lo(v.x) * r; a[1] += pg8::h_hi(v.x) * r; a[2] += pg8::h_lo(v.y) * r; a[3] += pg8::h_hi(v.y) * r;
+            a[4] += pg8::h_lo(v.z) * r; a[5] += pg8::h_hi(v.z) * r; a[6] += pg8::h_lo(v.w) * r; a[7] += pg8::h_hi(v.w) * r;
         }
         const float inv = 1.f / (float)(hi - lo), rs = pg8::rms_r(sb[t]);
         const u32x4 sv = *(const u32x4*)(base + (size_t)t * D);
         const f32x4 g0 = *(const f32x4*)(g + ch), g1 = *(const f32x4*)(g + ch + 4);
         u32x4 o;
-        o.x = cvt_pk_bf16((a[0] * inv - pg8::bf_lo(sv.x) * rs) * g0[0], (a[1] * inv - pg8::bf_hi(sv.x) * rs) * g0[1]);
-        o.y = cvt_pk_bf16((a[2] * inv - pg8::bf_lo(sv.y) * rs) * g0[2], (a[3] * inv - pg8::bf_hi(sv.y) * rs) * g0[3]);
-        o.z = cvt_pk_bf16((a[4] * inv - pg8::bf_lo(sv.z) * rs) * g1[0], (a[5] * inv - pg8::bf_hi(sv.z) * rs) * g1[1]);
-        o.w = cvt_pk_bf16((a[6] * inv - pg8::bf_lo(sv.w) * rs) * g1[2], (a[7] * inv - pg8::bf_hi(sv.w) * rs) * g1[3]);
+        o.x = cvt_pk_bf16((a[0] * inv - pg8::h_lo(sv.x) * rs) * g0[0], (a[1] * inv - pg8::h_hi(sv.x) * rs) * g0[1]);
+        o.y = cvt_pk_bf16((a[2] * inv - pg8::h_lo(sv.y) * rs) * g0[2], (a[3] * inv - pg8::h_hi(sv.y) * rs) * g0[3]);
+        o.z = cvt_pk_bf16((a[4] * inv - pg8::h_lo(sv.z) * rs) * g1[0], (a[5] * inv - pg8::h_hi(sv.z) * rs) * g1[1]);
+        o.w = cvt_pk_bf16((a[6] * inv - pg8::h_lo(sv.w) * rs) * g1[2], (a[7] * inv - pg8::h_hi(sv.w) * rs) * g1[3]);
         *(u32x4*)(MX + (size_t)tg * D + ch) = o;
     }
 }
@@ -537,10 +549,10 @@
     }
     nloc = mine > 0u ? mine : 1u; nx = cnt > 0u ? cnt : 1u;
 }
-__device__ __forceinline__ void xcd_barrier(const XcdBarrier& b) {
+__device__ __forceinline__ void xcd_barrier(const XcdBarrier& b, bool tid0) {
     asm volatile("s_waitcnt vmcnt(0)" ::: "memory");
     __syncthreads();
-    if (threadIdx.x == 0) {
+    if (tid0) {
         unsigned* bar = b.bar;
         __builtin_amdgcn_s_waitcnt(0);
         unsigned nloc = b.st[0], nx = b.st[1];
@@ -577,11 +589,12 @@
     LAS unsigned char* lds = (LAS unsigned char*)lds_raw;
     cg::grid_group grid = cg::this_grid();
     const int G = gridDim.x;
+    const int wave_s = __builtin_amdgcn_readfirstlane((int)threadIdx.x >> 6);
     volatile LAS unsigned* bar_st = (volatile LAS unsigned*)(lds + LDS_BYTES - 16);
     if (threadIdx.x == 0) { bar_st[0] = 0u; bar_st[1] = 0u; }
     __syncthreads();
-#define GRID_BAR() do { ArgsP A_ = get_args(); XcdBarrier b_; b_.bar = (unsigned*)(A_->ws + WS_BAR); b_.x = xb_xcc_id(); b_.st = bar_st; xcd_barrier(b_); } while (0)
-#define IDS() int tid_ = threadIdx.x; asm volatile("" : "+v"(tid_)); const int lane = tid_ & 63, wave = __builtin_amdgcn_readfirstlane(tid_ >> 6); \
+#define GRID_BAR() do { ArgsP A_ = get_args(); XcdBarrier b_; b_.bar = (unsigned*)(A_->ws + WS_BAR); b_.x = xb_xcc_id(); b_.st = bar_st; xcd_barrier(b_, tid_now(wave_s) == 0); } while (0)
+#define IDS() const int tid_ = tid_now(wave_s); const int lane = tid_ & 63, wave = wave_s; \
     const int gw = blockIdx.x * NWAVES + wave, NGW = gridDim.x * NWAVES, gtid = blockIdx.x * (NWAVES * 64) + tid_, nthr = gridDim.x * NWAVES * 64; (void)lane; (void)gw; (void)NGW; (void)gtid; (void)nthr;
 
     {
@@ -591,22 +604,22 @@
 #pragma unroll 1
         for (int j = 0; j < 2; ++j) {
             const float* wq = A->in[3] + (size_t)j * D * 3 * D; const float* ga = A->in[2] + j * D;
-            conv_mat(wq, D, 3 * D, WSP(WS_WQK) + (size_t)j * 4096 * D, 0, 0, 0, 2048, nullptr, ga, QSCALE, scr, rot, gw, NGW, lane);
-            conv_mat(wq, D, 3 * D, WSP(WS_WQK) + (size_t)j * 4096 * D, 0, 2048, 2048, 4096, nullptr, ga, 1.f, scr, rot, gw, NGW, lane);
-            conv_mat(wq, D, 3 * D, WSP(WS_WV) + (size_t)j * D * D, 0, 0, 4096, 6144, nullptr, ga, 1.f, scr, rot, gw, NGW, lane);
-            conv_mat(A->in[5] + (size_t)j * D * D, D, D, WSP(WS_WO) + (size_t)j * D * D, 0, 0, 0, D, nullptr, nullptr, 1.f, scr, rot, gw, NGW, lane);
+            conv_mat(wq, D, 3 * D, WSP(WS_WQK) + (size_t)j * 4096 * D, 0, 0, 0, 2048, nullptr, ga, QSCALE, 1, scr, rot, gw, NGW, lane);
+            conv_mat(wq, D, 3 * D, WSP(WS_WQK) + (size_t)j * 4096 * D, 0, 2048, 2048, 4096, nullptr, ga, 1.f, 1, scr, rot, gw, NGW, lane);
+            conv_mat(wq, D, 3 * D, WSP(WS_WV) + (size_t)j * D * D, 0, 0, 4096, 6144, nullptr, ga, 1.f, 1, scr, rot, gw, NGW, lane);
+            conv_mat(A->in[5] + (size_t)j * D * D, D, D, WSP(WS_WO) + (size_t)j * D * D, 0, 0, 0, D, nullptr, nullptr, 1.f, 0, scr, rot, gw, NGW, lane);
 #pragma unroll 1
             for (int gI = 0; gI < 4; ++gI)
-                conv_mat(A->in[8] + ((size_t)j * 4 + gI) * 512 * 512, 512, 512, WSP(WS_WPOOL) + (size_t)j * D * 512, 0, gI * 512, 0, 512, A->in[9] + j * D + gI * 512, nullptr, 1.f, scr, rot, gw, NGW, lane);
+                conv_mat(A->in[8] + ((size_t)j * 4 + gI) * 512 * 512, 512, 512, WSP(WS_WPOOL) + (size_t)j * D * 512, 0, gI * 512, 0, 512, A->in[9] + j * D + gI * 512, nullptr, 1.f, 0, scr, rot, gw, NGW, lane);
         }
 #pragma unroll 1
         for (int i = 0; i < DEPTH; ++i) {
             bf16_t* wgu_t = WSP(WS_WGU) + (size_t)i * 2 * DFF * D;
-            conv_mat(A->in[11] + (size_t)i * D * DFF, D, DFF, wgu_t, 1, 0, 0, DFF, nullptr, A->in[10] + i * D, 1.f, scr, rot, gw, NGW, lane);
-            conv_mat(A->in[12] + (size_t)i * D * DFF, D, DFF, wgu_t, 2, 0, 0, DFF, nullptr, A->in[10] + i * D, 1.f, scr, rot, gw, NGW, lane);
-            conv_mat(A->in[13] + (size_t)i * DFF * D, DFF, D, WSP(WS_WD) + (size_t)i * D * DFF, 0, 0, 0, D, nullptr, nullptr, 1.f, scr, rot, gw, NGW, lane);
-            conv_mat(A->in[15] + (size_t)i * D * D, D, D, WSP(WS_WPG) + (size_t)i * D * D, 0, 0, 0, D, nullptr, A->in[14] + i * D, 1.f, scr, rot, gw, NGW, lane);
-            conv_mat(A->in[17] + (size_t)i * PLE * D, PLE, D, WSP(WS_WPP) + (size_t)i * D * PLE, 0, 0, 0, D, nullptr, nullptr, 1.f, scr, rot, gw, NGW, lane);
+            conv_mat(A->in[11] + (size_t)i * D * DFF, D, DFF, wgu_t, 1, 0, 0, DFF, nullptr, A->in[10] + i * D, 1.f, 1, scr, rot, gw, NGW, lane);
+            conv_mat(A->in[12] + (size_t)i * D * DFF, D, DFF, wgu_t, 2, 0, 0, DFF, nullptr, A->in[10] + i * D, 1.f, 1, scr, rot, gw, NGW, lane);
+            conv_mat(A->in[13] + (size_t)i * DFF * D, DFF, D, WSP(WS_WD) + (size_t)i * D * DFF, 0, 0, 0, D, nullptr, nullptr, 1.f, 0, scr, rot, gw, NGW, lane);
+            conv_mat(A->in[15] + (size_t)i * D * D, D, D, WSP(WS_WPG) + (size_t)i * D * D, 0, 0, 0, D, nullptr, A->in[14] + i * D, 1.f, 1, scr, rot, gw, NGW, lane);
+            conv_mat(A->in[17] + (size_t)i * PLE * D, PLE, D, WSP(WS_WPP) + (size_t)i * D * PLE, 0, 0, 0, D, nullptr, nullptr, 1.f, 0, scr, rot, gw, NGW, lane);
         }
         const f32x4* p4 = (const f32x4*)A->in[1]; u32x2* pb = (u32x2*)WSP(WS_PB);
         for (int idx = gtid; idx < DEPTH * NTOK * PLE / 4; idx += nthr) {
@@ -618,7 +631,7 @@
         xb_ssq_phase(A->in[0], WSP(WS_H), ssq, gw, NGW, lane);
     }
     grid.sync();
-    { ArgsP A = get_args(); if (threadIdx.x == 0) (void)xb_add((unsigned*)(A->ws + WS_BAR) + XB_XCNT(xb_xcc_id()), 1u); }
+    { ArgsP A = get_args(); if (tid_now(wave_s) == 0) (void)xb_add((unsigned*)(A->ws + WS_BAR) + XB_XCNT(xb_xcc_id()), 1u); }
 
 #define SSQ(n) ((float*)(A->ws + WS_SSQ) + (size_t)(n) * NTOK)
 #define XBCUR WSP((i & 1) ? WS_H2 : WS_H)
@@ -632,14 +645,14 @@
                 pg8::StaticOrder S; S.init(NTOK, 4096, G, (int)blockIdx.x);
                 pg8::Gemm g{XBCUR, WSP(WS_WQK) + (size_t)j * 4096 * D, NTOK, 4096, D, D, 0, 0};
                 pg8::EpiBf16 E{WSP(WS_QK), 4096, A->in[4] + j * 3 * D, SSQ(3 * i), 8, QSCALE};
-                pg8::gemm_phase(lds, g, S, E);
+                pg8::gemm_phase<true>(lds, g, S, E, wave_s);
             }
             {
                 ArgsP A = get_args();
                 pg8::StaticOrder S; S.init(D, NTOK, G, (int)blockIdx.x);
                 pg8::Gemm g{WSP(WS_WV) + (size_t)j * D * D, XBCUR, D, NTOK, D, D, 0, 0};
                 pg8::EpiVT E{WSP(WS_VT), A->in[4] + j * 3 * D + 4096, SSQ(3 * i)};
-                pg8::gemm_phase(lds, g, S, E);
+                pg8::gemm_phase<true>(lds, g, S, E, wave_s);
             }
             GRID_BAR();
             { ArgsP A = get_args(); IDS(); attn_phase(WSP(WS_QK), WSP(WS_VT), A->in[6] + (size_t)j * NH * 15 * 31, WSP(WS_O), lds, tid_, wave, lane); }
@@ -648,8 +661,8 @@
                 ArgsP A = get_args();
                 pg8::StaticOrder S; S.init(NTOK, D, G, (int)blockIdx.x);
                 pg8::Gemm g{WSP(WS_O), WSP(WS_WO) + (size_t)j * D * D, NTOK, D, D, D, 0, 0};
-                pg8::EpiResid E{i == 0 ? A->in[0] : (const float*)(A->ws + WS_X), (float*)(A->ws + WS_X), XBCUR, SSQ(3 * i + 1)};
-                pg8::gemm_phase(lds, g, S, E);
+                pg8::EpiResid E{XBCUR, SSQ(3 * i + 1)};
+                pg8::gemm_phase<false>(lds, g, S, E, wave_s);
             }
             GRID_BAR();
         } else {
@@ -659,8 +672,8 @@
                 ArgsP A = get_args();
                 pg8::StaticOrder S; S.init(NTOK, D, G, (int)blockIdx.x);
                 pg8::Gemm g{WSP(WS_O), WSP(WS_WPOOL) + (size_t)j * D * 512, NTOK, D, 512, D, 1, 512};
-                pg8::EpiResid E{(const float*)(A->ws + WS_X), (float*)(A->ws + WS_X), XBCUR, SSQ(3 * i + 1)};
-                pg8::gemm_phase(lds, g, S, E);
+                pg8::EpiResid E{XBCUR, SSQ(3 * i + 1)};
+                pg8::gemm_phase<false>(lds, g, S, E, wave_s);
             }
             GRID_BAR();
         }
@@ -669,34 +682,34 @@
             pg8::StaticOrder S; S.init(NTOK, 2 * DFF, G, (int)blockIdx.x);
             pg8::Gemm g{XBCUR, WSP(WS_WGU) + (size_t)i * 2 * DFF * D, NTOK, 2 * DFF, D, D, 0, 0};
             pg8::EpiGU E{WSP(WS_ACT), SSQ(3 * i + 1)};
-            pg8::gemm_phase(lds, g, S, E);
+            pg8::gemm_phase<true>(lds, g, S, E, wave_s);
         }
         {
             ArgsP A = get_args();
             pg8::StaticOrder S; S.init(NTOK, D, G, (int)blockIdx.x);
             pg8::Gemm g{WSP(WS_PB) + (size_t)i * NTOK * PLE, WSP(WS_WPP) + (size_t)i * D * PLE, NTOK, D, PLE, PLE, 0, 0};
             pg8::EpiBf16 E{WSP(WS_PP), D, nullptr, nullptr, 0, 1.f};
-            pg8::gemm_phase(lds, g, S, E);
+            pg8::gemm_phase<false>(lds, g, S, E, wave_s);
         }
         GRID_BAR();
         {
             ArgsP A = get_args();
             pg8::StaticOrder S; S.init(NTOK, D, G, (int)blockIdx.x);
             pg8::Gemm g{WSP(WS_ACT), WSP(WS_WD) + (size_t)i * D * DFF, NTOK, D, DFF, DFF, 0, 0};
-            pg8::EpiResid E{(const float*)(A->ws + WS_X), (float*)(A->ws + WS_X), XBCUR, SSQ(3 * i + 2)};
-            pg8::gemm_phase(lds, g, S, E);
+            pg8::EpiResid E{XBCUR, SSQ(3 * i + 2)};
+            pg8::gemm_phase<false>(lds, g, S, E, wave_s);
         }
         GRID_BAR();
         {
             ArgsP A = get_args();
             pg8::StaticOrder S; S.init(NTOK, D, G, (int)blockIdx.x);
             pg8::Gemm g{XBCUR, WSP(WS_WPG) + (size_t)i * D * D, NTOK, D, D, D, 0, 0};
-            pg8::EpiPle E{(float*)(A->ws + WS_X), XBNXT, WSP(WS_PP), A->in[16] + i * D, SSQ(3 * i + 2), SSQ(3 * i + 3)};
-            pg8::gemm_phase(lds, g, S, E);
+            pg8::EpiPle E{XBCUR, XBNXT, WSP(WS_PP), A->in[16] + i * D, SSQ(3 * i + 2), SSQ(3 * i + 3)};
+            pg8::gemm_phase<true>(lds, g, S, E, wave_s);
         }
         GRID_BAR();
     }
-    { ArgsP A = get_args(); IDS(); final_norm_phase((const float*)(A->ws + WS_X), SSQ(12), A->in[18], A->out, gtid, nthr); }
+    { ArgsP A = get_args(); IDS(); final_norm_phase(WSP(WS_H), SSQ(12), A->in[18], A->out, gtid, nthr); }
 }
 
 extern "C" void kernel_launch(void* const* d_in, const int* in_sizes, int n_in, void* d_out, int out_size, void* d_ws, size_t ws_size, hipStream_t stream) {
```

Result: faster. 3.460 ms (-5.8%).
